# Kernel tuning notes

Hardware: AMD Instinct MI355X
Metric: run time of the kernel (lower is better)

The kernel has to match this reference:

```python
"""One sandwich-normalised hybrid decoder layer.

Token mixing: one combined input projection feeds two parallel mixers on the same normalised input:
  A) native sparse attention (compressed / top-k selected blocks / sliding window, gated), 8 heads x 64
  B) RWKV-7 time mixing (data-dependent decay, delta-rule vector-valued state), 8 heads x 64
Each branch is projected to D_MODEL, the two are merged by per-channel sigmoid gates, then one output projection.
Channel mixing: dense SwiGLU FFN. RMSNorm before and after every sub-layer.

Inputs : x (BATCH, SEQ, D_MODEL) float32; per-layer weights stacked on a leading DEPTH axis.
Output : (BATCH, SEQ, D_MODEL)
"""
import jax, jax.numpy as jnp
from jax import lax

D_MODEL = 1024
BATCH = 4
SEQ = 8192
DEPTH = 1

NSA_HEADS = 8
NSA_KV_GROUPS = 2
HEAD_DIM = 64
NSA_WIDTH = NSA_HEADS * HEAD_DIM
KV_WIDTH = NSA_KV_GROUPS * HEAD_DIM
CMP_LEN = 32
CMP_STRIDE = 16
CMP_HIDDEN = 256
SLC_LEN = 64
SLC_TOPK = 16
WINDOW = 512
Q_BLOCK = 128
ROPE_THETA = 10000.0
RWKV_HEADS = 8
RWKV_HEAD = 64
RWKV_WIDTH = RWKV_HEADS * RWKV_HEAD
DECAY_LORA = 32
AAA_LORA = 32
GATE_LORA = 96
LNX_EPS = 64e-5
D_FF = ((-(-8 * D_MODEL // 3) + 255) // 256) * 256
NORM_EPS = 1e-6
BIG = 1e30

SPLIT_SIZES = (NSA_WIDTH, KV_WIDTH, KV_WIDTH, KV_WIDTH, KV_WIDTH, KV_WIDTH, KV_WIDTH, 3 * NSA_HEADS,
               RWKV_WIDTH, RWKV_WIDTH, RWKV_WIDTH, DECAY_LORA, AAA_LORA, GATE_LORA, 2 * D_MODEL)
IN_COLS = sum(SPLIT_SIZES)


def _split_points():
    pts, acc = [], 0
    for s in SPLIT_SIZES[:-1]:
        acc += s
        pts.append(acc)
    return pts


def rms_norm(x, g):
    xf = x.astype(jnp.float32)
    y = xf * lax.rsqrt(jnp.mean(xf * xf, axis=-1, keepdims=True) + NORM_EPS)
    return (y * g.astype(jnp.float32)).astype(x.dtype)


def rope_tables(n, dim):
    inv = 1.0 / (ROPE_THETA ** (jnp.arange(0, dim, 2, dtype=jnp.float32) / dim))
    ang = jnp.arange(n, dtype=jnp.float32)[:, None] * inv[None, :]
    return jnp.cos(ang), jnp.sin(ang)


def apply_rope(x, cos, sin):
    x1, x2 = jnp.split(x.astype(jnp.float32), 2, axis=-1)
    c, s = cos[None, :, None, :], sin[None, :, None, :]
    return jnp.concatenate([x1 * c - x2 * s, x1 * s + x2 * c], axis=-1).astype(x.dtype)


def token_shift(z, mu):
    prev = jnp.pad(z, ((0, 0), (1, 0), (0, 0)))[:, :-1]
    return z + (prev - z) * mu


def masked_softmax(s, mask):
    s = jnp.where(mask, s.astype(jnp.float32), -BIG)
    return jnp.where(mask, jax.nn.softmax(s, axis=-1), 0.0)


def compress(z, pe, w1, b1, w2):
    bsz, seq, groups, dim = z.shape
    n_cmp = (seq - CMP_LEN) // CMP_STRIDE + 1
    idx = jnp.arange(n_cmp)[:, None] * CMP_STRIDE + jnp.arange(CMP_LEN)[None, :]
    blk = z[:, idx] + pe[None, None, :, None, :]
    blk = blk.transpose(0, 1, 3, 2, 4).reshape(bsz, n_cmp, groups, CMP_LEN * dim)
    return jax.nn.gelu(blk @ w1 + b1) @ w2


def nsa_attention(q, k_cmp, v_cmp, k_slc, v_slc, k_win, v_win, gate_logits,
                  pe_k, w1_k, b1_k, w2_k, pe_v, w1_v, b1_v, w2_v):
    bsz, seq = q.shape[:2]
    G, R, d = NSA_KV_GROUPS, NSA_HEADS // NSA_KV_GROUPS, HEAD_DIM
    scale = d ** -0.5
    cos, sin = rope_tables(seq, d)

    kc = compress(k_cmp, pe_k, w1_k, b1_k, w2_k)
    vc = compress(v_cmp, pe_v, w1_v, b1_v, w2_v)
    n_cmp = kc.shape[1]
    cmp_start = jnp.arange(n_cmp) * CMP_STRIDE
    cmp_end = cmp_start + CMP_LEN - 1
    n_slc = seq // SLC_LEN
    n_sel = min(SLC_TOPK, n_slc)
    slc_start = jnp.arange(n_slc) * SLC_LEN
    overlap = ((cmp_start[:, None] < slc_start[None, :] + SLC_LEN)
               & (cmp_end[:, None] >= slc_start[None, :])).astype(jnp.float32)

    q_plain = q.reshape(bsz, seq, G, R, d)
    q_rot = apply_rope(q, cos, sin).reshape(bsz, seq, G, R, d)
    k_slc_blk = apply_rope(k_slc, cos, sin).reshape(bsz, n_slc, SLC_LEN, G, d).transpose(0, 3, 1, 2, 4)
    v_slc_blk = v_slc.reshape(bsz, n_slc, SLC_LEN, G, d).transpose(0, 3, 1, 2, 4)
    pad = ((0, 0), (WINDOW, 0), (0, 0), (0, 0))
    k_win_pad = jnp.pad(apply_rope(k_win, cos, sin), pad)
    v_win_pad = jnp.pad(v_win, pad)
    gate = jax.nn.sigmoid(gate_logits).reshape(bsz, seq, 3, G, R)

    b_ix = jnp.arange(bsz)[:, None, None, None]
    g_ix = jnp.arange(G)[None, :, None, None]
    blk_ids = jnp.arange(n_slc)
    in_blk = jnp.arange(SLC_LEN)
    win_off = jnp.arange(WINDOW + Q_BLOCK) - WINDOW

    def query_block(i):
        q0 = i * Q_BLOCK
        t = q0 + jnp.arange(Q_BLOCK)
        qp = lax.dynamic_slice_in_dim(q_plain, q0, Q_BLOCK, 1)
        qr = lax.dynamic_slice_in_dim(q_rot, q0, Q_BLOCK, 1)
        gb = lax.dynamic_slice_in_dim(gate, q0, Q_BLOCK, 1)

        s_c = jnp.einsum('bqgrd,bngd->bgrqn', qp, kc) * scale
        p_c = masked_softmax(s_c, cmp_end[None, :] <= t[:, None])
        o_c = jnp.einsum('bgrqn,bngd->bqgrd', p_c.astype(vc.dtype), vc)

        imp = jnp.einsum('bgrqn,nj->bgqj', p_c, overlap)
        cur = (t // SLC_LEN)[:, None]
        imp = jnp.where(blk_ids[None, :] > cur, -BIG, imp)
        imp = jnp.where((blk_ids[None, :] == 0) | (blk_ids[None, :] == cur), BIG, imp)
        _, sel = lax.top_k(imp, n_sel)

        k_sel = k_slc_blk[b_ix, g_ix, sel].reshape(bsz, G, Q_BLOCK, n_sel * SLC_LEN, d)
        v_sel = v_slc_blk[b_ix, g_ix, sel].reshape(bsz, G, Q_BLOCK, n_sel * SLC_LEN, d)
        pos = (sel[..., None] * SLC_LEN + in_blk).reshape(bsz, G, Q_BLOCK, n_sel * SLC_LEN)
        s_s = jnp.einsum('bqgrd,bgqkd->bgrqk', qr, k_sel) * scale
        p_s = masked_softmax(s_s, (pos <= t[:, None])[:, :, None])
        o_s = jnp.einsum('bgrqk,bgqkd->bqgrd', p_s.astype(v_sel.dtype), v_sel)

        k_w = lax.dynamic_slice_in_dim(k_win_pad, q0, WINDOW + Q_BLOCK, 1)
        v_w = lax.dynamic_slice_in_dim(v_win_pad, q0, WINDOW + Q_BLOCK, 1)
        kpos = q0 + win_off
        m_w = ((kpos[None, :] <= t[:, None]) & (kpos[None, :] > t[:, None] - WINDOW)
               & (kpos[None, :] >= 0))
        s_w = jnp.einsum('bqgrd,bkgd->bgrqk', qr, k_w) * scale
        p_w = masked_softmax(s_w, m_w)
        o_w = jnp.einsum('bgrqk,bkgd->bqgrd', p_w.astype(v_w.dtype), v_w)

        o = (gb[:, :, 0, :, :, None] * o_c + gb[:, :, 1, :, :, None] * o_s
             + gb[:, :, 2, :, :, None] * o_w)
        return o.reshape(bsz, Q_BLOCK, NSA_WIDTH)

    out = lax.map(query_block, jnp.arange(seq // Q_BLOCK))
    return out.transpose(1, 0, 2, 3).reshape(bsz, seq, NSA_WIDTH)


def rwkv7_time_mix(r, k, v, w_lo, a_lo, g_lo, mu_r, mu_k, mu_v, mu_w, mu_a, mu_g,
                   w0, w_w2, a0, w_a2, w_g2, k_k, k_a, r_k, lnx_w, lnx_b):
    out_dtype = r.dtype
    bsz, seq, _ = r.shape
    H, N = RWKV_HEADS, RWKV_HEAD
    f32 = jnp.float32
    r = token_shift(r, mu_r).astype(f32)
    k = token_shift(k, mu_k).astype(f32)
    v = token_shift(v, mu_v).astype(f32)
    w_lo = token_shift(w_lo, mu_w)
    a_lo = token_shift(a_lo, mu_a)
    g_lo = token_shift(g_lo, mu_g)

    w_log = -jax.nn.softplus(-(w0 + jnp.tanh(w_lo) @ w_w2).astype(f32)) - 0.5
    decay = jnp.exp(-jnp.exp(w_log))
    a = jax.nn.sigmoid((a0 + a_lo @ w_a2).astype(f32))
    g = jax.nn.sigmoid(g_lo) @ w_g2

    kk = (k * k_k).reshape(bsz, seq, H, N)
    kk = kk / jnp.maximum(jnp.sqrt(jnp.sum(kk * kk, axis=-1, keepdims=True)), 1e-12)
    k = k * (1.0 + (a - 1.0) * k_a)

    def heads(z):
        return z.reshape(bsz, seq, H, N).transpose(1, 0, 2, 3)

    xs = (heads(r), heads(decay), heads(k), heads(v), kk.transpose(1, 0, 2, 3), heads(a))

    def step(state, inp):
        r_t, w_t, k_t, v_t, kk_t, a_t = inp
        s_kk = jnp.einsum('bhij,bhj->bhi', state, kk_t)
        state = (state * w_t[:, :, None, :] - s_kk[..., None] * (kk_t * a_t)[:, :, None, :]
                 + v_t[..., None] * k_t[:, :, None, :])
        return state, jnp.einsum('bhij,bhj->bhi', state, r_t)

    _, y = lax.scan(step, jnp.zeros((bsz, H, N, N), f32), xs)
    y = y.transpose(1, 0, 2, 3)
    mean = jnp.mean(y, axis=-1, keepdims=True)
    var = jnp.mean(jnp.square(y - mean), axis=-1, keepdims=True)
    y = ((y - mean) * lax.rsqrt(var + LNX_EPS)).reshape(bsz, seq, H * N) * lnx_w + lnx_b
    rh, kh, vh = r.reshape(bsz, seq, H, N), k.reshape(bsz, seq, H, N), v.reshape(bsz, seq, H, N)
    bonus = (jnp.sum(rh * kh * r_k, axis=-1, keepdims=True) * vh).reshape(bsz, seq, H * N)
    return ((y + bonus) * g).astype(out_dtype)


def hybrid_layer(x, norm1_pre, norm1_post, w_in,
                 cmp_pe_k, cmp_w1_k, cmp_b1_k, cmp_w2_k, cmp_pe_v, cmp_w1_v, cmp_b1_v, cmp_w2_v,
                 mu_r, mu_k, mu_v, mu_w, mu_a, mu_g, w0, w_w2, a0, w_a2, w_g2,
                 k_k, k_a, r_k, lnx_w, lnx_b, w_branch_a, w_branch_b, w_out,
                 norm2_pre, norm2_post, w_gate, w_up, w_down):
    bsz, seq, _ = x.shape
    h = rms_norm(x, norm1_pre)
    z = h @ w_in
    (q, kc, vc, ks, vs, kw, vw, nsa_g, r, k, v, w_lo, a_lo, g_lo, merge_g) = jnp.split(
        z, _split_points(), axis=-1)

    def kvh(t):
        return t.reshape(bsz, seq, NSA_KV_GROUPS, HEAD_DIM)

    o_a = nsa_attention(q.reshape(bsz, seq, NSA_HEADS, HEAD_DIM), kvh(kc), kvh(vc), kvh(ks), kvh(vs),
                        kvh(kw), kvh(vw), nsa_g,
                        cmp_pe_k, cmp_w1_k, cmp_b1_k, cmp_w2_k, cmp_pe_v, cmp_w1_v, cmp_b1_v, cmp_w2_v)
    o_b = rwkv7_time_mix(r, k, v, w_lo, a_lo, g_lo, mu_r, mu_k, mu_v, mu_w, mu_a, mu_g,
                         w0, w_w2, a0, w_a2, w_g2, k_k, k_a, r_k, lnx_w, lnx_b)

    gate_a, gate_b = jnp.split(jax.nn.sigmoid(merge_g), 2, axis=-1)
    mixed = (gate_a * (o_a @ w_branch_a) + gate_b * (o_b @ w_branch_b)) @ w_out
    x = x + rms_norm(mixed, norm1_post)

    h2 = rms_norm(x, norm2_pre)
    f = (jax.nn.silu(h2 @ w_gate) * (h2 @ w_up)) @ w_down
    return x + rms_norm(f, norm2_post)


def setup_inputs(seed: int = 0) -> dict:
    key = jax.random.key(seed)
    ks = iter(jax.random.split(key, 40))
    f32 = jnp.float32

    def nrm(shape, scale):
        return scale * jax.random.normal(next(ks), shape, f32)

    def unif(shape, lo, hi):
        return jax.random.uniform(next(ks), shape, f32, lo, hi)

    L = DEPTH
    return {
        'x': jax.random.normal(next(ks), (BATCH, SEQ, D_MODEL), f32),
        'norm1_pre': 1.0 + nrm((L, D_MODEL), 0.05),
        'norm1_post': 1.0 + nrm((L, D_MODEL), 0.05),
        'w_in': nrm((L, D_MODEL, IN_COLS), D_MODEL ** -0.5),
        'cmp_pe_k': nrm((L, CMP_LEN, HEAD_DIM), 0.1),
        'cmp_w1_k': nrm((L, CMP_LEN * HEAD_DIM, CMP_HIDDEN), (CMP_LEN * HEAD_DIM) ** -0.5),
        'cmp_b1_k': nrm((L, CMP_HIDDEN), 0.01),
        'cmp_w2_k': nrm((L, CMP_HIDDEN, HEAD_DIM), 2.0 * CMP_HIDDEN ** -0.5),
        'cmp_pe_v': nrm((L, CMP_LEN, HEAD_DIM), 0.1),
        'cmp_w1_v': nrm((L, CMP_LEN * HEAD_DIM, CMP_HIDDEN), (CMP_LEN * HEAD_DIM) ** -0.5),
        'cmp_b1_v': nrm((L, CMP_HIDDEN), 0.01),
        'cmp_w2_v': nrm((L, CMP_HIDDEN, HEAD_DIM), 2.0 * CMP_HIDDEN ** -0.5),
        'mu_r': unif((L, RWKV_WIDTH), 0.0, 1.0),
        'mu_k': unif((L, RWKV_WIDTH), 0.0, 1.0),
        'mu_v': unif((L, RWKV_WIDTH), 0.0, 1.0),
        'mu_w': unif((L, DECAY_LORA), 0.0, 1.0),
        'mu_a': unif((L, AAA_LORA), 0.0, 1.0),
        'mu_g': unif((L, GATE_LORA), 0.0, 1.0),
        'w0': unif((L, RWKV_WIDTH), -3.0, 0.5),
        'w_w2': nrm((L, DECAY_LORA, RWKV_WIDTH), 0.1),
        'a0': nrm((L, RWKV_WIDTH), 0.1),
        'w_a2': nrm((L, AAA_LORA, RWKV_WIDTH), 0.1),
        'w_g2': nrm((L, GATE_LORA, RWKV_WIDTH), GATE_LORA ** -0.5),
        'k_k': 0.85 + nrm((L, RWKV_WIDTH), 0.02),
        'k_a': 1.0 + nrm((L, RWKV_WIDTH), 0.02),
        'r_k': nrm((L, RWKV_HEADS, RWKV_HEAD), 0.1),
        'lnx_w': 1.0 + nrm((L, RWKV_WIDTH), 0.05),
        'lnx_b': nrm((L, RWKV_WIDTH), 0.01),
        'w_branch_a': nrm((L, NSA_WIDTH, D_MODEL), NSA_WIDTH ** -0.5),
        'w_branch_b': nrm((L, RWKV_WIDTH, D_MODEL), RWKV_WIDTH ** -0.5),
        'w_out': nrm((L, D_MODEL, D_MODEL), D_MODEL ** -0.5),
        'norm2_pre': 1.0 + nrm((L, D_MODEL), 0.05),
        'norm2_post': 1.0 + nrm((L, D_MODEL), 0.05),
        'w_gate': nrm((L, D_MODEL, D_FF), D_MODEL ** -0.5),
        'w_up': nrm((L, D_MODEL, D_FF), D_MODEL ** -0.5),
        'w_down': nrm((L, D_FF, D_MODEL), D_FF ** -0.5),
    }


def reference(x, norm1_pre, norm1_post, w_in,
              cmp_pe_k, cmp_w1_k, cmp_b1_k, cmp_w2_k, cmp_pe_v, cmp_w1_v, cmp_b1_v, cmp_w2_v,
              mu_r, mu_k, mu_v, mu_w, mu_a, mu_g, w0, w_w2, a0, w_a2, w_g2,
              k_k, k_a, r_k, lnx_w, lnx_b, w_branch_a, w_branch_b, w_out,
              norm2_pre, norm2_post, w_gate, w_up, w_down):
    layer_params = (norm1_pre, norm1_post, w_in,
                    cmp_pe_k, cmp_w1_k, cmp_b1_k, cmp_w2_k, cmp_pe_v, cmp_w1_v, cmp_b1_v, cmp_w2_v,
                    mu_r, mu_k, mu_v, mu_w, mu_a, mu_g, w0, w_w2, a0, w_a2, w_g2,
                    k_k, k_a, r_k, lnx_w, lnx_b, w_branch_a, w_branch_b, w_out,
                    norm2_pre, norm2_post, w_gate, w_up, w_down)
    for layer in range(DEPTH):
        x = hybrid_layer(x, *[p[layer] for p in layer_params])
    return x
```

## Files before the change

kernel.hip:

```cpp
#include <hip/hip_runtime.h>
#include <cstdio>
#include <cstdint>

#define LAS __attribute__((address_space(3)))
#define GAS __attribute__((address_space(1)))
typedef unsigned short bf16_t;
typedef short bf16x8 __attribute__((ext_vector_type(8)));
typedef short bf16x4 __attribute__((ext_vector_type(4)));
typedef float f32x4 __attribute__((ext_vector_type(4)));
typedef float f32x2 __attribute__((ext_vector_type(2)));
typedef unsigned u32x4 __attribute__((ext_vector_type(4)));
typedef unsigned u32x2 __attribute__((ext_vector_type(2)));
typedef __bf16 bf16x2_t __attribute__((ext_vector_type(2)));

constexpr int BATCH = 4, SEQ = 8192, DM = 1024, NTOK = BATCH * SEQ;
constexpr int DFF = 2816;
constexpr int ZP = 2560;
constexpr int C_Q = 0, C_KC = 512, C_VC = 640, C_R = 768, C_K = 1280, C_V = 1792,
              C_WLO = 2304, C_ALO = 2336, C_GLO = 2368, C_NG = 2464;
constexpr float QSCALE = 0.125f * 1.4426950408889634f;
constexpr float LOG2E = 1.4426950408889634f;

__device__ __forceinline__ unsigned cvtpk(float lo, float hi) { f32x2 v = {lo, hi}; bf16x2_t b = __builtin_convertvector(v, bf16x2_t); return __builtin_bit_cast(unsigned, b); }
__device__ __forceinline__ bf16_t f2bf(float f) { return (bf16_t)(cvtpk(f, 0.f) & 0xffffu); }
__device__ __forceinline__ float bf2f(bf16_t h) { return __builtin_bit_cast(float, ((unsigned)h) << 16); }
__device__ __forceinline__ float bflo(unsigned w) { return __builtin_bit_cast(float, w << 16); }
__device__ __forceinline__ float bfhi(unsigned w) { return __builtin_bit_cast(float, w & 0xffff0000u); }
__device__ __forceinline__ float fast_exp2(float x) { return __builtin_amdgcn_exp2f(x); }
__device__ __forceinline__ float frcp(float x) { return __builtin_amdgcn_rcpf(x); }
__device__ __forceinline__ float sigmoidf_(float x) { return frcp(1.0f + __expf(-x)); }

namespace pg8 {
constexpr int BM = 256, BK = 64, HALF = 128, HTB = HALF * BK * 2, STAGE_BYTES = 8 * HTB, NXCD = 8, WGM = 8;
__host__ __device__ __forceinline__ int lds_byte(int r, int c) { const int st = (r >> 4) * 2 + (c >> 5), rr = r & 15, cc = c & 31, ob = rr * 64 + cc * 2; return st * 1024 + (ob ^ (((ob >> 9) & 1) << 5)); }
__host__ __device__ __forceinline__ void stage_rc(int b, int& R, int& C) { const int st = b / 1024, sb = b % 1024, swz = sb ^ (((sb >> 9) & 1) << 5); R = (st >> 1) * 16 + swz / 64; C = (st & 1) * 32 + (swz % 64) / 2; }
__host__ __device__ __forceinline__ int perm32(int rho) { const int n = rho >> 4, i = rho & 15; return 8 * (i >> 2) + 4 * n + (i & 3); }

struct Unit { int pm, pn; const char* a; const char* b; int part; };
struct Gemm { int K; int lda; unsigned kstepA; int unused_; };

struct StaticOrder {
    int nM, nN, nwg, G, c; const char* A; const char* Bt; size_t tstepA, tstepB;
    __device__ void init(const void* A_, const void* Bt_, int M, int N, int K, int lda, int G_, int c_) { nM = M / BM; nN = N / BM; nwg = nM * nN; G = G_; c = c_; A = (const char*)A_; Bt = (const char*)Bt_; tstepA = (size_t)BM * lda * 2; tstepB = (size_t)BM * K * 2; }
    __device__ bool next(int i, Unit& u) const {
        const long L = (long)i * G + c; if (L >= nwg) return false;
        int wgid = (int)L; { const int q = nwg / NXCD, r = nwg % NXCD, xcd = wgid % NXCD, off = wgid / NXCD; wgid = (xcd < r ? xcd * (q + 1) : r * (q + 1) + (xcd - r) * q) + off; }
        const int nig = WGM * nN, gid = wgid / nig, fm = gid * WGM, gsz = (nM - fm) < WGM ? (nM - fm) : WGM;
        u.pm = fm + ((wgid % nig) % gsz); u.pn = (wgid % nig) / gsz; u.a = A + (size_t)u.pm * tstepA; u.b = Bt + (size_t)u.pn * tstepB; u.part = 1; return true;
    }
};
struct TwoPartOrder {
    StaticOrder S; size_t a2off, b2off;
    __device__ bool next(int i, Unit& u) const { if (!S.next(i >> 1, u)) return false; u.part = i & 1; if (i & 1) { u.a += a2off; u.b += b2off; } return true; }
};

template <class Epi, class Sched>
__device__ __forceinline__ void gemm_phase(LAS unsigned char* lds, const Gemm g, const Sched& S, const Epi& E) {
    int tid_ = threadIdx.x; asm volatile("" : "+v"(tid_));
    const int tid = tid_, wid = __builtin_amdgcn_readfirstlane(tid >> 6), lane = tid & 63, wr = wid >> 2, wc = wid & 3, fr = lane & 15, fq = lane >> 4;
    const int K = g.K, nt = K / BK;
    unsigned voffA[2], voffB[2];
#pragma unroll
    for (int i = 0; i < 2; ++i) { int R, C; stage_rc(tid * 16 + i * 8192, R, C); const int Rb = Epi::PERM ? ((R & ~31) + perm32(R & 31)) : R;
        voffA[i] = (unsigned)(R * g.lda + C) * 2u; voffB[i] = (unsigned)(Rb * K + C) * 2u; }
    const size_t kstepA = (size_t)g.kstepA, kstepB = (size_t)(BK * 2);
    const size_t hstepA = (size_t)HALF * g.lda * 2, hstepB = (size_t)HALF * K * 2;
    const unsigned ldsw = (unsigned)wid * 1024u;
    const int aoff = lds_byte(wr * 64 + fr, fq * 8), boff = lds_byte(wc * 32 + fr, fq * 8);
#define PG8_SA(b, h) (((b) * 2 + (h)) * HTB)
#define PG8_SB(b, h) ((4 + (b) * 2 + (h)) * HTB)
#define PG8_STAGE(bufoff, gbase, voff) do { _Pragma("unroll") for (int _i = 0; _i < 2; ++_i) \
        __builtin_amdgcn_global_load_lds((const unsigned*)((const char*)(gbase) + (voff)[_i]), (LAS unsigned*)(lds + (bufoff) + ldsw + _i * 8192), 16, 0, 0); } while (0)
#define PG8_LDA(dst, b, h) do { _Pragma("unroll") for (int m = 0; m < 4; ++m) _Pragma("unroll") for (int k = 0; k < 2; ++k) dst[m][k] = *(const LAS bf16x8*)(lds + PG8_SA(b, h) + aoff + m * 2048 + k * 1024); } while (0)
#define PG8_LDB(dst, b, h) do { _Pragma("unroll") for (int n = 0; n < 2; ++n) _Pragma("unroll") for (int k = 0; k < 2; ++k) dst[n][k] = *(const LAS bf16x8*)(lds + PG8_SB(b, h) + boff + n * 2048 + k * 1024); } while (0)
#define PG8_MMA(ai, bj, At, Bt) do { __builtin_amdgcn_s_setprio(1); _Pragma("unroll") for (int m = 0; m < 4; ++m) _Pragma("unroll") for (int n = 0; n < 2; ++n) _Pragma("unroll") for (int k = 0; k < 2; ++k) \
        acc[ai][bj][m][n] = __builtin_amdgcn_mfma_f32_16x16x32_bf16(Bt[n][k], At[m][k], acc[ai][bj][m][n], 0, 0, 0); __builtin_amdgcn_s_setprio(0); } while (0)
#define PG8_WAIT_V(n) asm volatile("s_waitcnt vmcnt(" #n ")" ::: "memory")
#define PG8_WAIT_L(n) asm volatile("s_waitcnt lgkmcnt(" #n ")" ::: "memory")
#define PG8_BAR __builtin_amdgcn_s_barrier()
#define PG8_SCHED __builtin_amdgcn_sched_barrier(0)
    Unit cur, nxt; int ui = 0;
    if (!S.next(0, cur)) return;
    f32x4 acc[2][2][4][2];
#pragma unroll
    for (int a = 0; a < 2; ++a)
#pragma unroll
        for (int b = 0; b < 2; ++b)
#pragma unroll
            for (int m = 0; m < 4; ++m)
#pragma unroll
                for (int n = 0; n < 2; ++n) acc[a][b][m][n] = (f32x4){0.f, 0.f, 0.f, 0.f};
    bf16x8 At[4][2], B0[2][2], B1[2][2];
    const char* cA = cur.a; const char* cB = cur.b;
    PG8_STAGE(PG8_SB(0, 0), cB, voffB); PG8_STAGE(PG8_SB(0, 1), cB + hstepB, voffB); PG8_STAGE(PG8_SA(0, 0), cA, voffA); PG8_STAGE(PG8_SA(0, 1), cA + hstepA, voffA);
    if (wr == 1) PG8_BAR;
    PG8_WAIT_V(2); PG8_BAR;
    PG8_STAGE(PG8_SB(1, 0), cB + kstepB, voffB); PG8_STAGE(PG8_SA(1, 0), cA + kstepA, voffA); PG8_STAGE(PG8_SB(1, 1), cB + hstepB + kstepB, voffB);
    PG8_WAIT_V(6); PG8_BAR;
    for (;;) {
        const bool has_next = S.next(ui + 1, nxt);
        const char* nA = has_next ? nxt.a : cA; const char* nB = has_next ? nxt.b : cB;
        for (int t = 0; t < nt; t += 2) {
            const bool last = (t == nt - 2);
            const char* a1 = cA + (size_t)(t + 1) * kstepA;
            const char* a2 = last ? nA : cA + (size_t)(t + 2) * kstepA; const char* b2 = last ? nB : cB + (size_t)(t + 2) * kstepB;
            const char* a3 = a2 + kstepA; const char* b3 = b2 + kstepB;
            PG8_LDB(B0, 0, 0); PG8_LDB(B1, 0, 1); PG8_SCHED; PG8_LDA(At, 0, 0); PG8_STAGE(PG8_SA(1, 1), a1 + hstepA, voffA);
            PG8_WAIT_V(8); PG8_WAIT_L(0); PG8_BAR; PG8_MMA(0, 0, At, B0); PG8_MMA(0, 1, At, B1); PG8_BAR; PG8_SCHED;
            PG8_LDA(At, 0, 1); PG8_STAGE(PG8_SB(0, 0), b2, voffB); PG8_STAGE(PG8_SB(0, 1), b2 + hstepB, voffB); PG8_STAGE(PG8_SA(0, 0), a2, voffA);
            PG8_WAIT_V(8); PG8_WAIT_L(0); PG8_BAR; PG8_MMA(1, 0, At, B0); PG8_MMA(1, 1, At, B1); PG8_BAR; PG8_SCHED;
            PG8_LDB(B0, 1, 0); PG8_LDB(B1, 1, 1); PG8_SCHED; PG8_LDA(At, 1, 0); PG8_STAGE(PG8_SA(0, 1), a2 + hstepA, voffA);
            PG8_WAIT_V(8); PG8_WAIT_L(0); PG8_BAR; PG8_MMA(0, 0, At, B0); PG8_MMA(0, 1, At, B1); PG8_BAR; PG8_SCHED;
            PG8_LDA(At, 1, 1); PG8_STAGE(PG8_SB(1, 0), b3, voffB); PG8_STAGE(PG8_SB(1, 1), b3 + hstepB, voffB); PG8_STAGE(PG8_SA(1, 0), a3, voffA);
            PG8_WAIT_V(8); PG8_WAIT_L(0); PG8_BAR; PG8_MMA(1, 0, At, B0); PG8_MMA(1, 1, At, B1); PG8_BAR; PG8_SCHED;
        }
        if (wr == 0) PG8_BAR;
        const bool midpart = Epi::TWO_PART && (cur.part == 0);
        if (midpart) E.mid(acc, cur, wr, wc, fr, fq); else E(acc, cur, wr, wc, fr, fq);
        if (!has_next) break;
        if (!midpart) {
#pragma unroll
        for (int a = 0; a < 2; ++a)
#pragma unroll
            for (int b = 0; b < 2; ++b)
#pragma unroll
                for (int m = 0; m < 4; ++m)
#pragma unroll
                    for (int n = 0; n < 2; ++n) acc[a][b][m][n] = (f32x4){0.f, 0.f, 0.f, 0.f};
        }
        cur = nxt; cA = nA; cB = nB; ++ui;
        if (wr == 1) PG8_BAR;
    }
    PG8_WAIT_V(0);
    PG8_BAR;
#undef PG8_SA
#undef PG8_SB
#undef PG8_STAGE
#undef PG8_LDA
#undef PG8_LDB
#undef PG8_MMA
#undef PG8_WAIT_V
#undef PG8_WAIT_L
#undef PG8_BAR
#undef PG8_SCHED
}
}

typedef f32x4 AccT[2][2][4][2];

__device__ __forceinline__ int vt_keypos(int t) { const int u = (t >> 2) & 15; return (t & ~63) | ((((u & 8) | ((u & 3) << 1) | ((u >> 2) & 1))) << 2) | (t & 3); }
struct EpiZ {
    static constexpr bool PERM = true, TWO_PART = false;
    __device__ __forceinline__ void mid(AccT& acc, const pg8::Unit& u, int wr, int wc, int fr, int fq) const {}
    bf16_t* ZA; bf16_t* MG; bf16_t* QR; bf16_t* VST; bf16_t* VWT; bf16_t* KSB; bf16_t* KWB; const float* rope;
    __device__ __forceinline__ void operator()(const AccT& acc, const pg8::Unit& u, int wr, int wc, int fr, int fq) const {
        const int pn = u.pn, row0 = u.pm * 256 + wr * 64 + fr, cin = wc * 32 + 8 * fq, c8 = 4 * (wc & 1) + fq;
#pragma unroll
        for (int ai = 0; ai < 2; ++ai)
#pragma unroll
            for (int m = 0; m < 4; ++m) {
                const int row = row0 + ai * 128 + m * 16, t = row & (SEQ - 1);
#pragma unroll
                for (int bj = 0; bj < 2; ++bj) {
                    f32x4 v0 = acc[ai][bj][m][0], v1 = acc[ai][bj][m][1];
                    const int c = pn * 256 + bj * 128 + cin;
                    const bool isq = pn < 2, iskv = (pn == 3 || pn == 4);
                    if (isq || (iskv && bj == 0)) {
                        if (isq) { v0 = v0 * QSCALE; v1 = v1 * QSCALE; u32x4 w; w.x = cvtpk(v0[0], v0[1]); w.y = cvtpk(v0[2], v0[3]); w.z = cvtpk(v1[0], v1[1]); w.w = cvtpk(v1[2], v1[3]);
                            *(u32x4*)(ZA + (size_t)row * ZP + c) = w; }
                        const float* rp = rope + ((size_t)t * 32 + 4 * c8) * 2; const f32x4 r0 = *(const f32x4*)rp, r1 = *(const f32x4*)(rp + 4);
                        f32x4 o1, o2;
                        o1[0] = v0[0] * r0[0] - v1[0] * r0[1]; o2[0] = v0[0] * r0[1] + v1[0] * r0[0];
                        o1[1] = v0[1] * r0[2] - v1[1] * r0[3]; o2[1] = v0[1] * r0[3] + v1[1] * r0[2];
                        o1[2] = v0[2] * r1[0] - v1[2] * r1[1]; o2[2] = v0[2] * r1[1] + v1[2] * r1[0];
                        o1[3] = v0[3] * r1[2] - v1[3] * r1[3]; o2[3] = v0[3] * r1[3] + v1[3] * r1[2];
                        u32x4 w; w.x = cvtpk(o1[0], o1[1]); w.y = cvtpk(o1[2], o1[3]); w.z = cvtpk(o2[0], o2[1]); w.w = cvtpk(o2[2], o2[3]);
                        if (isq) *(u32x4*)(QR + (size_t)row * 512 + c) = w;
                        else { bf16_t* KB = (pn == 3) ? KSB : KWB; *(u32x4*)(KB + (((size_t)((row >> 13) * 2 + (wc >> 1)) * SEQ + t) * 64 + 32 * (wc & 1) + 8 * fq)) = w; }
                    } else if (iskv) {
                        bf16_t* VT = (pn == 3) ? VST : VWT; const int gg = wc >> 1, d0 = 32 * (wc & 1) + 8 * fq, b = row >> 13;
                        bf16_t* base = VT + ((((size_t)(b * 2 + gg) * 128 + (t >> 6)) * 64 + d0) * 64) + (vt_keypos(t) & 63);
#pragma unroll
                        for (int e = 0; e < 4; ++e) { base[e * 64] = f2bf(v0[e]); base[(4 + e) * 64] = f2bf(v1[e]); }
                    } else {
                        u32x4 w; w.x = cvtpk(v0[0], v0[1]); w.y = cvtpk(v0[2], v0[3]); w.z = cvtpk(v1[0], v1[1]); w.w = cvtpk(v1[2], v1[3]);
                        if (pn < 12) *(u32x4*)(ZA + (size_t)row * ZP + ((pn >= 5) ? c - 512 : c)) = w; else *(u32x4*)(MG + (size_t)row * 2048 + (c - 3072)) = w;
                    }
                }
            }
    }
};
__device__ __forceinline__ float gelu_tanh(float x) { const float u = 0.7978845608028654f * (x + 0.044715f * x * x * x); const float e = fast_exp2(u * (2.0f * LOG2E)); const float th = 1.0f - 2.0f * frcp(e + 1.0f); return 0.5f * x * (1.0f + th); }
struct EpiCmp {
    static constexpr bool PERM = true, TWO_PART = false;
    __device__ __forceinline__ void mid(AccT& acc, const pg8::Unit& u, int wr, int wc, int fr, int fq) const {}
    bf16_t* H; const float* b1p;
    __device__ __forceinline__ void operator()(const AccT& acc, const pg8::Unit& u, int wr, int wc, int fr, int fq) const {
        const int kv = u.pm >> 4, rt = u.pm & 15; const int row0 = rt * 256 + wr * 64 + fr;
#pragma unroll
        for (int bj = 0; bj < 2; ++bj) { const int c = bj * 128 + wc * 32 + 8 * fq; const f32x4 ba = *(const f32x4*)(b1p + kv * 256 + c), bb = *(const f32x4*)(b1p + kv * 256 + c + 4);
#pragma unroll
            for (int ai = 0; ai < 2; ++ai)
#pragma unroll
                for (int m = 0; m < 4; ++m) { const int row = row0 + ai * 128 + m * 16; const f32x4 v0 = acc[ai][bj][m][0] + ba, v1 = acc[ai][bj][m][1] + bb;
                    u32x4 w; w.x = cvtpk(gelu_tanh(v0[0]), gelu_tanh(v0[1])); w.y = cvtpk(gelu_tanh(v0[2]), gelu_tanh(v0[3])); w.z = cvtpk(gelu_tanh(v1[0]), gelu_tanh(v1[1])); w.w = cvtpk(gelu_tanh(v1[2]), gelu_tanh(v1[3]));
                    *(u32x4*)(H + ((size_t)kv * 4096 + row) * 256 + c) = w; } }
    }
};
struct EpiMerge {
    static constexpr bool PERM = true, TWO_PART = true;
    const bf16_t* MG; bf16_t* MIXP;
    static __device__ __forceinline__ void ratio4(f32x4& r, unsigned a0, unsigned a1, unsigned b0, unsigned b1) {
        r[0] = (1.f + __expf(-bflo(b0))) * frcp(1.f + __expf(-bflo(a0))); r[1] = (1.f + __expf(-bfhi(b0))) * frcp(1.f + __expf(-bfhi(a0)));
        r[2] = (1.f + __expf(-bflo(b1))) * frcp(1.f + __expf(-bflo(a1))); r[3] = (1.f + __expf(-bfhi(b1))) * frcp(1.f + __expf(-bfhi(a1))); }
    __device__ __forceinline__ void mid(AccT& acc, const pg8::Unit& u, int wr, int wc, int fr, int fq) const {
        const unsigned off0 = (unsigned)(u.pm * 256 + wr * 64 + fr) * 4096u + (unsigned)(u.pn * 256 + wc * 32 + 8 * fq) * 2u;
        const char* mg = (const char*)MG;
        u32x4 ga[2][2], gb[2][2];
#define EM_LOAD(BUF, GRP) do { _Pragma("unroll") for (int bj = 0; bj < 2; ++bj) { const unsigned off = off0 + (unsigned)((((GRP) >> 2) * 128 + ((GRP) & 3) * 16)) * 4096u + (unsigned)(bj * 256); \
            ga[BUF][bj] = *(const u32x4*)(mg + off); gb[BUF][bj] = *(const u32x4*)(mg + off + 2048u); } } while (0)
        EM_LOAD(0, 0);
#pragma unroll
        for (int grp = 0; grp < 8; ++grp) { const int ai = grp >> 2, m = grp & 3, cb = grp & 1;
            if (grp + 1 < 8) EM_LOAD((grp + 1) & 1, grp + 1);
#pragma unroll
            for (int bj = 0; bj < 2; ++bj) { f32x4 r0, r1; ratio4(r0, ga[cb][bj].x, ga[cb][bj].y, gb[cb][bj].x, gb[cb][bj].y); ratio4(r1, ga[cb][bj].z, ga[cb][bj].w, gb[cb][bj].z, gb[cb][bj].w);
                acc[ai][bj][m][0] = acc[ai][bj][m][0] * r0; acc[ai][bj][m][1] = acc[ai][bj][m][1] * r1; }
            asm volatile("" ::: "memory"); }
#undef EM_LOAD
    }
    __device__ __forceinline__ void operator()(const AccT& acc, const pg8::Unit& u, int wr, int wc, int fr, int fq) const {
        const int row0 = u.pm * 256 + wr * 64 + fr, c0 = u.pn * 256 + wc * 32 + 8 * fq;
#pragma unroll
        for (int ai = 0; ai < 2; ++ai)
#pragma unroll
            for (int m = 0; m < 4; ++m) { const int row = row0 + ai * 128 + m * 16;
#pragma unroll
                for (int bj = 0; bj < 2; ++bj) { const int c = c0 + bj * 128; const u32x4 gw = *(const u32x4*)(MG + (size_t)row * 2048 + 1024 + c); const f32x4 a = acc[ai][bj][m][0], b2 = acc[ai][bj][m][1];
                    u32x4 w; w.x = cvtpk(a[0] * sigmoidf_(bflo(gw.x)), a[1] * sigmoidf_(bfhi(gw.x))); w.y = cvtpk(a[2] * sigmoidf_(bflo(gw.y)), a[3] * sigmoidf_(bfhi(gw.y)));
                    w.z = cvtpk(b2[0] * sigmoidf_(bflo(gw.z)), b2[1] * sigmoidf_(bfhi(gw.z))); w.w = cvtpk(b2[2] * sigmoidf_(bflo(gw.w)), b2[3] * sigmoidf_(bfhi(gw.w)));
                    *(u32x4*)(MIXP + (size_t)row * 1024 + c) = w; } }
    }
};
struct EpiBf16Plain {
    static constexpr bool PERM = true, TWO_PART = false;
    bf16_t* O; int ldc;
    __device__ __forceinline__ void mid(AccT& acc, const pg8::Unit& u, int wr, int wc, int fr, int fq) const {}
    __device__ __forceinline__ void operator()(const AccT& acc, const pg8::Unit& u, int wr, int wc, int fr, int fq) const {
        const int row0 = u.pm * 256 + wr * 64 + fr, c0 = u.pn * 256 + wc * 32 + 8 * fq;
#pragma unroll
        for (int ai = 0; ai < 2; ++ai)
#pragma unroll
            for (int m = 0; m < 4; ++m) { const int row = row0 + ai * 128 + m * 16;
#pragma unroll
                for (int bj = 0; bj < 2; ++bj) { const f32x4 v0 = acc[ai][bj][m][0], v1 = acc[ai][bj][m][1];
                    u32x4 w; w.x = cvtpk(v0[0], v0[1]); w.y = cvtpk(v0[2], v0[3]); w.z = cvtpk(v1[0], v1[1]); w.w = cvtpk(v1[2], v1[3]);
                    *(u32x4*)(O + (size_t)row * ldc + c0 + bj * 128) = w; } }
    }
};
struct EpiSwiGLU {
    static constexpr bool PERM = true, TWO_PART = false;
    __device__ __forceinline__ void mid(AccT& acc, const pg8::Unit& u, int wr, int wc, int fr, int fq) const {}
    bf16_t* ACT;
    __device__ __forceinline__ void operator()(const AccT& acc, const pg8::Unit& u, int wr, int wc, int fr, int fq) const {
        const int row0 = u.pm * 256 + wr * 64 + fr, c = u.pn * 128 + wc * 32 + 8 * fq;
#pragma unroll
        for (int ai = 0; ai < 2; ++ai)
#pragma unroll
            for (int m = 0; m < 4; ++m) { const int row = row0 + ai * 128 + m * 16; float o[8];
#pragma unroll
                for (int n = 0; n < 2; ++n)
#pragma unroll
                    for (int e = 0; e < 4; ++e) { const float gt = acc[ai][0][m][n][e], up = acc[ai][1][m][n][e]; o[n * 4 + e] = gt * sigmoidf_(gt) * up; }
                u32x4 w; w.x = cvtpk(o[0], o[1]); w.y = cvtpk(o[2], o[3]); w.z = cvtpk(o[4], o[5]); w.w = cvtpk(o[6], o[7]);
                *(u32x4*)(ACT + (size_t)row * DFF + c) = w; }
    }
};
struct CmpOrder {
    int c; const bf16_t* ZA; const bf16_t* W1kT; const bf16_t* W1vT;
    __device__ bool next(int i, pg8::Unit& u) const {
        if (i > 0 || c >= 32) return false;
        u.pm = c; u.pn = 0; const int kv = c >> 4, bg = (c >> 1) & 7, nt2 = c & 1, b = bg >> 1, gg = bg & 1;
        u.a = (const char*)(ZA + ((size_t)(b * SEQ + 16 * 256 * nt2)) * ZP + C_KC + kv * 128 + gg * 64);
        u.b = (const char*)(kv ? W1vT : W1kT); u.part = 1; return true;
    }
};

constexpr size_t MiB = 1u << 20;
constexpr size_t WS_CTL = 0, CTL_ZERO_BYTES = 64 * 1024;
constexpr size_t WS_WIN = 1 * MiB;
constexpr size_t WS_WA = 11 * MiB;
constexpr size_t WS_WB = 12 * MiB;
constexpr size_t WS_WOUT = 13 * MiB;
constexpr size_t WS_WGU = 15 * MiB;
constexpr size_t WS_WD = 26 * MiB;
constexpr size_t WS_W1K = 32 * MiB;
constexpr size_t WS_W1V = 33 * MiB;
constexpr size_t WS_ROPE = 34 * MiB;
constexpr size_t WS_B1P = 36 * MiB;
constexpr size_t WS_W2W = 36 * MiB + 65536;
constexpr size_t WS_W2A = WS_W2W + 32768, WS_WGT = WS_W2A + 32768;
constexpr size_t WS_BON = 37 * MiB;
constexpr size_t WS_XN = 40 * MiB;
constexpr size_t WS_ZA = 104 * MiB;
constexpr size_t WS_KSB = 264 * MiB, WS_KWB = 272 * MiB;
constexpr size_t WS_MG = 296 * MiB;
constexpr size_t WS_QR = 424 * MiB;
constexpr size_t WS_VST = 456 * MiB;
constexpr size_t WS_VWT = 464 * MiB;
constexpr size_t WS_KC = 472 * MiB;
constexpr size_t WS_VCT = 473 * MiB;
constexpr size_t WS_HID = 474 * MiB;
constexpr size_t WS_AA = 478 * MiB;
constexpr size_t WS_END = 512 * MiB;
constexpr int CW_BAR = 1024;
constexpr int CW_Q_POST = 768, CW_SCAN_DONE = 832;
constexpr int CW_Q_CHUNK = 5120, CW_Q_NSA = 128;

constexpr int RING_BYTES = 131072, LDSCTL_OFF = RING_BYTES, MISC_OFF = LDSCTL_OFF + 320, LDS_BYTES = 147456, NWAVES = 8;

typedef GAS unsigned gu32;
#define RLX_AGENT __ATOMIC_RELAXED, __HIP_MEMORY_SCOPE_AGENT
#define LDS_WAIT() asm volatile("s_waitcnt lgkmcnt(0)" ::: "memory")
#define VM_WAIT() asm volatile("s_waitcnt vmcnt(0)" ::: "memory")

#define XB_TMO      128
#define XB_XCNT(j)  (256  + 64 * (j))
#define XB_XSUB(j)  (1280 + 64 * (j))
#define XB_XGEN(j)  (2304 + 64 * (j))
#define XB_TOP      3328
#define XB_TOPGEN   3392
#define XCD_BAR_WORDS 3456
#define XB_SPIN_CAP (1u << 22)
__device__ __forceinline__ unsigned xb_ld(unsigned* p)              { return __hip_atomic_load(p, __ATOMIC_RELAXED, __HIP_MEMORY_SCOPE_AGENT); }
__device__ __forceinline__ unsigned xb_add(unsigned* p, unsigned v) { return __hip_atomic_fetch_add(p, v, __ATOMIC_RELAXED, __HIP_MEMORY_SCOPE_AGENT); }
__device__ __forceinline__ unsigned xb_xcc_id() { return (unsigned)__builtin_amdgcn_s_getreg((3 << 11) | 20) & 0xFu; }
#define XB_SPIN(cond, bar) do { unsigned _sp = 0; while (cond) { __builtin_amdgcn_s_sleep(1); \
    if ((++_sp & 255u) == 0u) { if (xb_ld(&(bar)[XB_TMO])) break; if (_sp > XB_SPIN_CAP) { atomicAdd(&(bar)[XB_TMO], 1u); break; } } } } while (0)
struct XcdBarrier { unsigned* bar; unsigned x; volatile LAS unsigned* st; };
__device__ __forceinline__ XcdBarrier xcd_barrier_post(unsigned* bar, volatile LAS unsigned* st) {
    XcdBarrier b; b.bar = bar; b.x = xb_xcc_id(); b.st = st;
    if (threadIdx.x == 0) (void)xb_add(&bar[XB_XCNT(b.x)], 1u);
    return b;
}
__device__ __forceinline__ void xcd_barrier_complete(unsigned* bar, unsigned x, unsigned& nloc, unsigned& nx) {
    const unsigned G = gridDim.x * gridDim.y * gridDim.z;
    unsigned sum, cnt, mine, sp = 0u;
    for (;;) {
        sum = 0u; cnt = 0u; mine = 0u;
#pragma unroll
        for (unsigned j = 0; j < 16; ++j) { const unsigned c = xb_ld(&bar[XB_XCNT(j)]); sum += c; cnt += (c > 0u) ? 1u : 0u; mine = (j == x) ? c : mine; }
        if (sum == G) break;
        __builtin_amdgcn_s_sleep(1);
        if ((++sp & 255u) == 0u) { if (xb_ld(&bar[XB_TMO])) break; if (sp > XB_SPIN_CAP) { atomicAdd(&bar[XB_TMO], 1u); break; } }
    }
    nloc = mine > 0u ? mine : 1u; nx = cnt > 0u ? cnt : 1u;
}
__device__ __forceinline__ void xcd_barrier(const XcdBarrier& b) {
    asm volatile("s_waitcnt vmcnt(0)" ::: "memory");
    __syncthreads();
    if (threadIdx.x == 0) {
        unsigned* bar = b.bar;
        __builtin_amdgcn_s_waitcnt(0);
        unsigned nloc = b.st[0], nx = b.st[1];
        if (nloc == 0u) { xcd_barrier_complete(bar, b.x, nloc, nx); b.st[0] = nloc; b.st[1] = nx; }
        const unsigned old = xb_add(&bar[XB_XSUB(b.x)], 1u);
        const unsigned gen = old / nloc;
        if (old + 1u == (gen + 1u) * nloc) {
            __builtin_amdgcn_fence(__ATOMIC_RELEASE, "agent");
            asm volatile("s_waitcnt vmcnt(0)" ::: "memory");
            const unsigned og = xb_add(&bar[XB_TOP], 1u);
            const unsigned tg = og / nx;
            if (og + 1u == (tg + 1u) * nx) xb_add(&bar[XB_TOPGEN], 1u);
            else XB_SPIN(xb_ld(&bar[XB_TOPGEN]) == tg, bar);
            __builtin_amdgcn_fence(__ATOMIC_ACQUIRE, "agent");
            xb_add(&bar[XB_XGEN(b.x)], 1u);
            asm volatile("s_waitcnt vmcnt(0)" ::: "memory");
        } else {
            XB_SPIN(xb_ld(&bar[XB_XGEN(b.x)]) == gen, bar);
            __builtin_amdgcn_fence(__ATOMIC_ACQUIRE, "agent");
            asm volatile("s_waitcnt vmcnt(0)" ::: "memory");
        }
    }
    __syncthreads();
}

struct Args { const float* in[36]; float* out; unsigned char* ws; };
struct Frame {
    const Args& A;
    LAS unsigned char* lds; volatile LAS unsigned* MISC; unsigned* ctl;
    int tid, lane, wave, vcu, G, gw, NGW, z; GAS unsigned char* wsb;
};
#define PHASE_FRAME(F, F0) Frame F = F0; asm volatile("" : "+v"(F.tid), "+v"(F.lane), "+s"(F.wave), "+s"(F.z), "+s"(F.wsb), "+s"(F.gw), "+s"(F.vcu))
enum { I_X = 0, I_N1PRE, I_N1POST, I_WIN, I_PEK, I_W1K, I_B1K, I_W2K, I_PEV, I_W1V, I_B1V, I_W2V, I_MUR, I_MUK, I_MUV, I_MUW, I_MUA, I_MUG, I_W0, I_WW2, I_A0, I_WA2, I_WG2,
       I_KK, I_KA, I_RK, I_LNXW, I_LNXB, I_WBA, I_WBB, I_WOUT, I_N2PRE, I_N2POST, I_WGATE, I_WUP, I_WDOWN };

__device__ __forceinline__ float wave_sum(float v) {
#pragma unroll
    for (int o = 1; o < 64; o <<= 1) v += __shfl_xor(v, o);
    return v;
}
__device__ __forceinline__ float dpp_sum(float v) {
    int x = __builtin_bit_cast(int, v);
#define DPP_ADD(ctrl, rm) { const int t_ = __builtin_amdgcn_update_dpp(0, x, ctrl, rm, 0xF, false); x = __builtin_bit_cast(int, __builtin_bit_cast(float, x) + __builtin_bit_cast(float, t_)); }
    DPP_ADD(0xB1, 0xF) DPP_ADD(0x4E, 0xF) DPP_ADD(0x141, 0xF) DPP_ADD(0x140, 0xF) DPP_ADD(0x142, 0xA) DPP_ADD(0x143, 0xC)
#undef DPP_ADD
    return __builtin_bit_cast(float, __builtin_amdgcn_readlane(x, 63));
}

__device__ __forceinline__ int rope_perm64(int pp) { const int c8 = pp >> 3, e = pp & 7; return (e < 4) ? 4 * c8 + e : 32 + 4 * c8 + (e - 4); }
__device__ __forceinline__ int zcol_src(int p) {
    if (p < 512) return (p & ~63) + rope_perm64(p & 63);
    if (p < 768) return p;
    if (p < 896) return 768 + ((p - 768) & ~63) + rope_perm64((p - 768) & 63);
    if (p < 1024) return p;
    if (p < 1152) return 1024 + ((p - 1024) & ~63) + rope_perm64((p - 1024) & 63);
    if (p < 1280) return p;
    if (p < 2816) return 1304 + (p - 1280);
    if (p < 2976) return 2840 + (p - 2816);
    if (p < 3000) return 1280 + (p - 2976);
    if (p < 3072) return -1;
    return 3000 + (p - 3072);
}
template <class Src>
__device__ __forceinline__ void transpose_item(const Src& src, int ldw, bf16_t* WT, int ldk, LAS float* scr, int kb, int nb, int lane) {
    const int k0 = 64 * kb, n0 = 32 * nb, kr = lane >> 3, nq = lane & 7;
    const float* cp = src(n0 + 4 * nq);
    f32x4 v[8];
#pragma unroll
    for (int i = 0; i < 8; ++i) v[i] = cp ? *(const f32x4*)(cp + (size_t)(k0 + 8 * i + kr) * ldw) : (f32x4){0.f, 0.f, 0.f, 0.f};
#pragma unroll
    for (int i = 0; i < 8; ++i) { LAS float* d = scr + (8 * i + kr) * 33 + 4 * nq; d[0] = v[i][0]; d[1] = v[i][1]; d[2] = v[i][2]; d[3] = v[i][3]; }
    LDS_WAIT(); asm volatile("" ::: "memory");
    const int c = lane & 7;
#pragma unroll
    for (int j = 0; j < 4; ++j) { const int n = (lane >> 3) + 8 * j; const LAS float* s = scr + (8 * c) * 33 + n;
        u32x4 o; o.x = cvtpk(s[0 * 33], s[1 * 33]); o.y = cvtpk(s[2 * 33], s[3 * 33]); o.z = cvtpk(s[4 * 33], s[5 * 33]); o.w = cvtpk(s[6 * 33], s[7 * 33]);
        *(u32x4*)(WT + (size_t)(n0 + n) * ldk + k0 + 8 * c) = o; }
    LDS_WAIT(); asm volatile("" ::: "memory");
}

__device__ __forceinline__ void p0_prologue(Frame& F0) {
    PHASE_FRAME(F, F0);
    LAS float* scr = (LAS float*)(F.lds + F.wave * 16384);
    const int gw = F.gw, NGW = F.NGW, lane = F.lane;
    constexpr int I_IN = 16 * 160, I_A = 8 * 32, I_O = 16 * 32, I_GU = 16 * 176, I_D = 44 * 32, I_1 = 32 * 8;
    constexpr int NITEMS = I_IN + 2 * I_A + I_O + I_GU + I_D + 2 * I_1;
    for (int it = gw; it < NITEMS; it += NGW) {
        int r = it;
        if (r < I_IN) { const float* W = F.A.in[(I_WIN) + F.z]; transpose_item([&](int n) -> const float* { const int s = zcol_src(n); return s < 0 ? nullptr : W + s; }, 5048, ((bf16_t*)(F.wsb + WS_WIN)), 1024, scr, r / 160, r % 160, lane); continue; } r -= I_IN;
        if (r < I_A) { const float* W = F.A.in[(I_WBA) + F.z]; transpose_item([&](int n) -> const float* { return W + n; }, 1024, ((bf16_t*)(F.wsb + WS_WA)), 512, scr, r / 32, r % 32, lane); continue; } r -= I_A;
        if (r < I_A) { const float* W = F.A.in[(I_WBB) + F.z]; transpose_item([&](int n) -> const float* { return W + n; }, 1024, ((bf16_t*)(F.wsb + WS_WB)), 512, scr, r / 32, r % 32, lane); continue; } r -= I_A;
        if (r < I_O) { const float* W = F.A.in[(I_WOUT) + F.z]; transpose_item([&](int n) -> const float* { return W + n; }, 1024, ((bf16_t*)(F.wsb + WS_WOUT)), 1024, scr, r / 32, r % 32, lane); continue; } r -= I_O;
        if (r < I_GU) { const float* Wg = F.A.in[(I_WGATE) + F.z]; const float* Wu = F.A.in[(I_WUP) + F.z];
            transpose_item([&](int n) -> const float* { const int tl = n >> 8, w = n & 255; return (w < 128) ? Wg + tl * 128 + w : Wu + tl * 128 + (w - 128); }, DFF, ((bf16_t*)(F.wsb + WS_WGU)), 1024, scr, r / 176, r % 176, lane); continue; } r -= I_GU;
        if (r < I_D) { const float* W = F.A.in[(I_WDOWN) + F.z]; transpose_item([&](int n) -> const float* { return W + n; }, 1024, ((bf16_t*)(F.wsb + WS_WD)), DFF, scr, r / 32, r % 32, lane); continue; } r -= I_D;
        if (r < I_1) { const float* W = F.A.in[(I_W1K) + F.z]; transpose_item([&](int n) -> const float* { return W + n; }, 256, ((bf16_t*)(F.wsb + WS_W1K)), 2048, scr, r / 8, r % 8, lane); continue; } r -= I_1;
        { const float* W = F.A.in[(I_W1V) + F.z]; transpose_item([&](int n) -> const float* { return W + n; }, 256, ((bf16_t*)(F.wsb + WS_W1V)), 2048, scr, r / 8, r % 8, lane); }
    }
    { const float* gp = F.A.in[(I_N1PRE) + F.z];
      f32x4 gv[4];
#pragma unroll
      for (int j = 0; j < 4; ++j) gv[j] = ((const f32x4*)gp)[lane + 64 * j];
      for (int m = gw; m < NTOK; m += 4 * NGW) {
        f32x4 v[4][4]; float ss[4];
#pragma unroll
        for (int q = 0; q < 4; ++q) { const f32x4* xr = (const f32x4*)(F.A.in[(I_X) + F.z] + (size_t)(m + q * NGW) * DM) + lane;
#pragma unroll
            for (int j = 0; j < 4; ++j) v[q][j] = xr[64 * j]; }
#pragma unroll
        for (int q = 0; q < 4; ++q) { float s = 0.f;
#pragma unroll
            for (int j = 0; j < 4; ++j) s += (v[q][j].x * v[q][j].x + v[q][j].y * v[q][j].y) + (v[q][j].z * v[q][j].z + v[q][j].w * v[q][j].w);
            ss[q] = __builtin_amdgcn_rsqf(wave_sum(s) * (1.f / DM) + 1e-6f); }
#pragma unroll
        for (int q = 0; q < 4; ++q) { u32x2* o8 = (u32x2*)(((bf16_t*)(F.wsb + WS_XN)) + (size_t)(m + q * NGW) * DM) + lane; const float rs = ss[q];
#pragma unroll
            for (int j = 0; j < 4; ++j) { u32x2 w; w.x = cvtpk(v[q][j].x * rs * gv[j].x, v[q][j].y * rs * gv[j].y); w.y = cvtpk(v[q][j].z * rs * gv[j].z, v[q][j].w * rs * gv[j].w); o8[64 * j] = w; } } } }
    { const int gt = gw * 64 + lane, NT = NGW * 64;
      for (int i = gt; i < SEQ * 32; i += NT) { const int t = i >> 5, f = i & 31; const float inv = 1.0f / powf(10000.0f, (float)(2 * f) / 64.0f); const float ang = (float)t * inv; float sn, cs; sincosf(ang, &sn, &cs); ((float*)(F.wsb + WS_ROPE))[2 * i] = cs; ((float*)(F.wsb + WS_ROPE))[2 * i + 1] = sn; } }
    { const int gt = gw * 64 + lane, NT = NGW * 64;
      for (int i = gt; i < 512 * 32; i += NT) { const int cch = i >> 5, r = i & 31; ((bf16_t*)(F.wsb + WS_W2W))[i] = f2bf(F.A.in[(I_WW2) + F.z][(size_t)r * 512 + cch]); ((bf16_t*)(F.wsb + WS_W2A))[i] = f2bf(F.A.in[(I_WA2) + F.z][(size_t)r * 512 + cch]); }
      for (int i = gt; i < 512 * 96; i += NT) { const int cch = i / 96, r = i % 96; ((bf16_t*)(F.wsb + WS_WGT))[i] = f2bf(F.A.in[(I_WG2) + F.z][(size_t)r * 512 + cch]); } }
    for (int o = gw; o < 512; o += NGW) { const int kv = o >> 8, j = o & 255; const float* pe = F.A.in[(kv ? I_PEV : I_PEK) + F.z]; const float* w1 = F.A.in[(kv ? I_W1V : I_W1K) + F.z]; float s = 0.f;
#pragma unroll
        for (int i = 0; i < 32; ++i) { const int k = lane + 64 * i; s += pe[k] * w1[(size_t)k * 256 + j]; }
        s = wave_sum(s); if (lane == 0) ((float*)(F.wsb + WS_B1P))[o] = s + F.A.in[(kv ? I_B1V : I_B1K) + F.z][j]; }
}

__device__ __forceinline__ void cmp_stage2(Frame& F0, int unit) {
    PHASE_FRAME(F, F0);
    const int lane = F.lane;
    for (int r_ = F.wave; r_ < 256; r_ += NWAVES) {
        const int kv = unit >> 4, m = (unit & 15) * 256 + r_, bg = m >> 9, n = m & 511;
        const float* w2 = F.A.in[(kv ? I_W2V : I_W2K) + F.z]; const int dcol = kv ? lane : rope_perm64(lane);
        const bf16_t* h = ((bf16_t*)(F.wsb + WS_HID)) + ((size_t)kv * 4096 + m) * 256; float s = 0.f;
        const unsigned hv0 = ((const unsigned*)h)[lane], hv1 = ((const unsigned*)h)[64 + lane];
#pragma unroll 8
        for (int j = 0; j < 64; ++j) { const unsigned a = __shfl(hv0, j), b = __shfl(hv1, j);
            s += bflo(a) * w2[(size_t)(2 * j) * 64 + dcol] + bfhi(a) * w2[(size_t)(2 * j + 1) * 64 + dcol] + bflo(b) * w2[(size_t)(128 + 2 * j) * 64 + dcol] + bfhi(b) * w2[(size_t)(129 + 2 * j) * 64 + dcol]; }
        if (n == 511) s = 0.f;
        if (kv == 0) ((bf16_t*)(F.wsb + WS_KC))[((size_t)bg * 512 + n) * 64 + lane] = f2bf(s); else ((bf16_t*)(F.wsb + WS_VCT))[((size_t)bg * 64 + lane) * 512 + vt_keypos(n)] = f2bf(s);
    }
}

__device__ __forceinline__ void rwkv_prep(Frame& F0) {
    PHASE_FRAME(F, F0);
    const int lane = F.lane, c0 = lane * 8;
    const float* ww2 = F.A.in[(I_WW2) + F.z]; const float* wa2 = F.A.in[(I_WA2) + F.z];
    for (int it = F.gw; it < NTOK / 4; it += F.NGW) {
        const int t0 = it * 4; float val[4];
#pragma unroll
        for (int q = 0; q < 4; ++q) { const int t = t0 + q; const float z = bf2f(((bf16_t*)(F.wsb + WS_ZA))[(size_t)t * ZP + C_WLO + lane]); const float zp = (t & (SEQ - 1)) ? bf2f(((bf16_t*)(F.wsb + WS_ZA))[(size_t)(t - 1) * ZP + C_WLO + lane]) : 0.f;
            const float mu = (lane < 32) ? F.A.in[(I_MUW) + F.z][lane] : F.A.in[(I_MUA) + F.z][lane - 32]; const float v = z + (zp - z) * mu; val[q] = (lane < 32) ? tanhf(v) : v; }
        float aw[4][8], aa[4][8];
#pragma unroll
        for (int q = 0; q < 4; ++q)
#pragma unroll
            for (int e = 0; e < 8; ++e) { aw[q][e] = 0.f; aa[q][e] = 0.f; }
#pragma unroll 4
        for (int i = 0; i < 32; ++i) {
            const f32x4 w0a = *(const f32x4*)(ww2 + (size_t)i * 512 + c0), w0b = *(const f32x4*)(ww2 + (size_t)i * 512 + c0 + 4);
            const f32x4 w1a = *(const f32x4*)(wa2 + (size_t)i * 512 + c0), w1b = *(const f32x4*)(wa2 + (size_t)i * 512 + c0 + 4);
#pragma unroll
            for (int q = 0; q < 4; ++q) { const float wv = __shfl(val[q], i), av = __shfl(val[q], 32 + i);
#pragma unroll
                for (int e = 0; e < 4; ++e) { aw[q][e] += wv * w0a[e]; aw[q][4 + e] += wv * w0b[e]; aa[q][e] += av * w1a[e]; aa[q][4 + e] += av * w1b[e]; } }
        }
        const f32x4 w0v0 = *(const f32x4*)(F.A.in[(I_W0) + F.z] + c0), w0v1 = *(const f32x4*)(F.A.in[(I_W0) + F.z] + c0 + 4), a0v0 = *(const f32x4*)(F.A.in[(I_A0) + F.z] + c0), a0v1 = *(const f32x4*)(F.A.in[(I_A0) + F.z] + c0 + 4);
#pragma unroll
        for (int q = 0; q < 4; ++q) { const int t = t0 + q; float lw[8]; unsigned ap[4];
#pragma unroll
            for (int e = 0; e < 8; ++e) { const float wl = ((e < 4) ? w0v0[e & 3] : w0v1[e & 3]) + aw[q][e];
                const float nx = -wl; const float sp = fmaxf(nx, 0.f) + log1pf(expf(-fabsf(nx)));
                lw[e] = -expf(-sp - 0.5f) * LOG2E; }
            *(f32x4*)(((float*)(F.wsb + WS_XN)) + (size_t)t * 512 + c0) = (f32x4){lw[0], lw[1], lw[2], lw[3]}; *(f32x4*)(((float*)(F.wsb + WS_XN)) + (size_t)t * 512 + c0 + 4) = (f32x4){lw[4], lw[5], lw[6], lw[7]};
#pragma unroll
            for (int e = 0; e < 4; ++e) { const float x0 = ((2 * e < 4) ? a0v0[(2 * e) & 3] : a0v1[(2 * e) & 3]) + aa[q][2 * e], x1 = ((2 * e + 1 < 4) ? a0v0[(2 * e + 1) & 3] : a0v1[(2 * e + 1) & 3]) + aa[q][2 * e + 1];
                ap[e] = cvtpk(sigmoidf_(x0), sigmoidf_(x1)); }
            *(u32x4*)(((bf16_t*)(F.wsb + WS_AA)) + (size_t)t * 512 + c0) = (u32x4){ap[0], ap[1], ap[2], ap[3]};
        }
    }
}

#define LDS_BAR() do { asm volatile("s_waitcnt lgkmcnt(0)" ::: "memory"); __builtin_amdgcn_s_barrier(); asm volatile("" ::: "memory"); } while (0)
#define LDS_SPIN_GE(PTR, TGT) do { while ((unsigned)__builtin_amdgcn_readfirstlane((int)*(volatile LAS unsigned*)(PTR)) < (unsigned)(TGT)) __builtin_amdgcn_s_sleep(1); asm volatile("" ::: "memory"); } while (0)
#define LDS_SIGNAL(LANE, PTR) do { asm volatile("s_waitcnt lgkmcnt(0)" ::: "memory"); if ((LANE) == 0) __hip_atomic_fetch_add((LAS unsigned*)(PTR), 1u, __ATOMIC_RELAXED, __HIP_MEMORY_SCOPE_WORKGROUP); asm volatile("" ::: "memory"); } while (0)
__device__ __forceinline__ int nsa_off(int row, int chunk) { return row * 128 + ((chunk ^ ((row >> 1) & 7)) << 4); }
constexpr int CP = 72, SLOT = 8192;
constexpr int L_ATR = 0, L_XA = 1 * SLOT, L_RTR = 3 * SLOT, L_XB = 4 * SLOT, L_BTR = 4 * SLOT, L_KTR = 5 * SLOT, L_BHC = 6 * SLOT, L_KCC = 7 * SLOT, L_VC = 8 * SLOT,
              L_PAR = 9 * SLOT, L_PAC = 10 * SLOT, L_PBC = 11 * SLOT, L_PBR = L_ATR, L_MBR = 12 * SLOT, L_SEG = 13 * SLOT + 1024, L_GC = L_SEG + 2048;
constexpr int CH_GT = 0, CH_WY = 8192, CH_HT = 16384, CH_Y0 = 24576, CH_BYTES = 32768;
__device__ __forceinline__ bf16x8 ldfrag(LAS unsigned char* L, int buf, int row0, int ks, int c, int g) { return *(const LAS bf16x8*)(L + buf + nsa_off(row0 + c, 4 * ks + g)); }
__device__ __forceinline__ void store_T(LAS unsigned char* L, int buf, int m0, int n0, const f32x4 v, int c, int g) { u32x2 w; w.x = cvtpk(v[0], v[1]); w.y = cvtpk(v[2], v[3]); *(LAS u32x2*)(L + buf + nsa_off(n0 + c, (m0 >> 3) + (g >> 1)) + 8 * (g & 1)) = w; }
__device__ __forceinline__ void store_R(LAS unsigned char* L, int buf, int m0, int n0, const f32x4 v, int c, int g) {
#pragma unroll
    for (int r = 0; r < 4; ++r) *(LAS bf16_t*)(L + buf + nsa_off(m0 + 4 * g + r, (n0 + c) >> 3) + 2 * ((n0 + c) & 7)) = f2bf(v[r]); }
__device__ __forceinline__ f32x4 ld_c4(LAS unsigned char* L, int buf, int row, int col0) { const u32x2 w = *(const LAS u32x2*)(L + buf + nsa_off(row, col0 >> 3) + 2 * (col0 & 7)); return (f32x4){bflo(w.x), bfhi(w.x), bflo(w.y), bfhi(w.y)}; }
#define MF16(a, b, cc) __builtin_amdgcn_mfma_f32_16x16x32_bf16(a, b, cc, 0, 0, 0)

__device__ __forceinline__ void rwkv_chunk_phase(Frame& F0, unsigned char* CH) {
    PHASE_FRAME(F, F0);
    const int lane = F.lane, w = F.wave, c = lane & 15, g = lane >> 4, mi = w >> 1, half = w & 1;
    LAS unsigned char* L = F.lds;
    const f32x4 Z4 = (f32x4){0.f, 0.f, 0.f, 0.f};
    LAS int* qslot = (LAS int*)(L + L_SEG + 4096);
    struct ChunkIn { u32x2 wc, wp, ac, ap, gc[3], gp[3]; bf16_t rz[9], kz[9], vz[9]; };
#define CHUNK_LOAD(D, CID) do { const int blk_ = (CID) >> 3, h_ = (CID) & 7, b_ = blk_ >> 7, ch_ = blk_ & 127; \
        { const int t_ = F.tid >> 3, q8_ = F.tid & 7; const size_t tk_ = (size_t)b_ * SEQ + 64 * ch_ + t_; const bool hp_ = (64 * ch_ + t_) != 0; \
          const bf16_t* zr_ = ((bf16_t*)(F.wsb + WS_ZA)) + tk_ * ZP; const bf16_t* zq_ = zr_ - ZP; const u32x2 z0_ = (u32x2){0u, 0u}; \
          D.wc = *(const u32x2*)(zr_ + C_WLO + 4 * q8_); D.wp = hp_ ? *(const u32x2*)(zq_ + C_WLO + 4 * q8_) : z0_; D.ac = *(const u32x2*)(zr_ + C_ALO + 4 * q8_); D.ap = hp_ ? *(const u32x2*)(zq_ + C_ALO + 4 * q8_) : z0_; \
          _Pragma("unroll") for (int k3_ = 0; k3_ < 3; ++k3_) { const int col_ = 12 * q8_ + 4 * k3_; D.gc[k3_] = *(const u32x2*)(zr_ + C_GLO + col_); D.gp[k3_] = hp_ ? *(const u32x2*)(zq_ + C_GLO + col_) : z0_; } } \
        { const int hj_ = h_ * 64 + lane; const size_t tok0_ = (size_t)b_ * SEQ + 64 * ch_ + 8 * w; const bool hp_ = (ch_ != 0) || (w != 0); const bf16_t* za_ = (bf16_t*)(F.wsb + WS_ZA); \
          D.rz[0] = hp_ ? za_[(tok0_ - 1) * ZP + C_R + hj_] : (bf16_t)0; D.kz[0] = hp_ ? za_[(tok0_ - 1) * ZP + C_K + hj_] : (bf16_t)0; D.vz[0] = hp_ ? za_[(tok0_ - 1) * ZP + C_V + hj_] : (bf16_t)0; \
          _Pragma("unroll") for (int s_ = 0; s_ < 8; ++s_) { const size_t tk_ = tok0_ + s_; D.rz[s_ + 1] = za_[tk_ * ZP + C_R + hj_]; D.kz[s_ + 1] = za_[tk_ * ZP + C_K + hj_]; D.vz[s_ + 1] = za_[tk_ * ZP + C_V + hj_]; } } } while (0)
    ChunkIn cin;
    const int hq = F.vcu & 7; unsigned* qhead = F.ctl + CW_Q_CHUNK + 64 * hq; LAS int* qslot2 = (LAS int*)(L + L_SEG + 4096);
    __syncthreads();
    if (F.tid == 0) qslot2[0] = (int)__hip_atomic_fetch_add(qhead, 1u, RLX_AGENT);
    __syncthreads();
    int blk = qslot2[0]; int nticket = 0;
    for (int it_ = 0;; ++it_) {
        if (blk >= 512) break;
        int h = hq; asm volatile("" : "+s"(h));
        CHUNK_LOAD(cin, blk * 8 + h);
        const int b = blk >> 7, chunk = blk & 127, chain = b * 8 + h;
        unsigned char* CB = CH + ((size_t)(chain * 128 + chunk)) * CH_BYTES;
        bf16x8 hbW[2], hbA[2], hbG[2][3]; float hw0[2], ha0[2];
        constexpr int L_TW = 3 * SLOT, L_TA = L_TW + 64 * 80, L_TG = L_TA + 64 * 80, L_LWS = 9 * SLOT, L_AAS = L_LWS + 64 * 65 * 4;
        {
            const int t = F.tid >> 3, q8 = F.tid & 7;
            { const u32x2 cw = cin.wc, pw = cin.wp; const f32x4 mu = *(const f32x4*)(F.A.in[(I_MUW) + F.z] + 4 * q8);
              float v[4]; const float c4[4] = {bflo(cw.x), bfhi(cw.x), bflo(cw.y), bfhi(cw.y)}, p4[4] = {bflo(pw.x), bfhi(pw.x), bflo(pw.y), bfhi(pw.y)};
#pragma unroll
              for (int e = 0; e < 4; ++e) { const float x_ = c4[e] + (p4[e] - c4[e]) * mu[e]; v[e] = 1.0f - 2.0f * frcp(1.0f + __expf(2.0f * x_)); }
              *(LAS u32x2*)(L + L_TW + t * 80 + 8 * q8) = (u32x2){cvtpk(v[0], v[1]), cvtpk(v[2], v[3])}; }
            { const u32x2 cw = cin.ac, pw = cin.ap; const f32x4 mu = *(const f32x4*)(F.A.in[(I_MUA) + F.z] + 4 * q8);
              float v[4]; const float c4[4] = {bflo(cw.x), bfhi(cw.x), bflo(cw.y), bfhi(cw.y)}, p4[4] = {bflo(pw.x), bfhi(pw.x), bflo(pw.y), bfhi(pw.y)};
#pragma unroll
              for (int e = 0; e < 4; ++e) v[e] = c4[e] + (p4[e] - c4[e]) * mu[e];
              *(LAS u32x2*)(L + L_TA + t * 80 + 8 * q8) = (u32x2){cvtpk(v[0], v[1]), cvtpk(v[2], v[3])}; }
#pragma unroll
            for (int k3 = 0; k3 < 3; ++k3) { const int col = 12 * q8 + 4 * k3; const u32x2 cw = cin.gc[k3], pw = cin.gp[k3]; const f32x4 mu = *(const f32x4*)(F.A.in[(I_MUG) + F.z] + col);
              float v[4]; const float c4[4] = {bflo(cw.x), bfhi(cw.x), bflo(cw.y), bfhi(cw.y)}, p4[4] = {bflo(pw.x), bfhi(pw.x), bflo(pw.y), bfhi(pw.y)};
#pragma unroll
              for (int e = 0; e < 4; ++e) v[e] = sigmoidf_(c4[e] + (p4[e] - c4[e]) * mu[e]);
              *(LAS u32x2*)(L + L_TG + t * 208 + 2 * col) = (u32x2){cvtpk(v[0], v[1]), cvtpk(v[2], v[3])}; }
#pragma unroll
        for (int q = 0; q < 2; ++q) { const int hc = h * 64 + 16 * (2 * half + q) + c;
        hbW[q] = *(const bf16x8*)(((bf16_t*)(F.wsb + WS_W2W)) + hc * 32 + 8 * g); hbA[q] = *(const bf16x8*)(((bf16_t*)(F.wsb + WS_W2A)) + hc * 32 + 8 * g);
#pragma unroll
        for (int ks = 0; ks < 3; ++ks) hbG[q][ks] = *(const bf16x8*)(((bf16_t*)(F.wsb + WS_WGT)) + hc * 96 + 32 * ks + 8 * g);
        hw0[q] = F.A.in[(I_W0) + F.z][hc]; ha0[q] = F.A.in[(I_A0) + F.z][hc]; }
            LDS_BAR();
        }
        {
            const bf16x8 aW = *(const LAS bf16x8*)(L + L_TW + (16 * mi + c) * 80 + 16 * g), aA = *(const LAS bf16x8*)(L + L_TA + (16 * mi + c) * 80 + 16 * g);
            bf16x8 aG[3];
#pragma unroll
            for (int ks = 0; ks < 3; ++ks) aG[ks] = *(const LAS bf16x8*)(L + L_TG + (16 * mi + c) * 208 + 64 * ks + 16 * g);
#pragma unroll
            for (int q = 0; q < 2; ++q) { const int ni = 2 * half + q, hc = h * 64 + 16 * ni + c;
                const bf16x8 bW = hbW[q], bA = hbA[q];
                const f32x4 dw = MF16(aW, bW, Z4), da = MF16(aA, bA, Z4);
                f32x4 dg = Z4;
#pragma unroll
                for (int ks = 0; ks < 3; ++ks) dg = MF16(aG[ks], hbG[q][ks], dg);
                const float w0c = hw0[q], a0c = ha0[q];
                bf16_t* gp = ((bf16_t*)(F.wsb + WS_XN)) + ((size_t)b * SEQ + 64 * chunk + 16 * mi + 4 * g) * 1024 + 512 + hc;
#pragma unroll
                for (int r = 0; r < 4; ++r) { const float wl = w0c + dw[r]; const float nx = -wl; const float sp = fmaxf(nx, 0.f) + __logf(1.0f + __expf(-fabsf(nx)));
                    ((LAS float*)(L + L_LWS))[(16 * mi + 4 * g + r) * 65 + 16 * ni + c] = -__expf(-sp - 0.5f) * LOG2E;
                    ((LAS float*)(L + L_AAS))[(16 * mi + 4 * g + r) * 65 + 16 * ni + c] = sigmoidf_(a0c + da[r]);
                    gp[(size_t)r * 1024] = f2bf(dg[r]); } }
            LDS_BAR();
        }
        {
            const int j = lane, seg = w, hj = h * 64 + j; const size_t tok0 = (size_t)b * SEQ + 64 * chunk + 8 * seg;
            const float mur = F.A.in[(I_MUR) + F.z][hj], muk = F.A.in[(I_MUK) + F.z][hj], muv = F.A.in[(I_MUV) + F.z][hj], kkc = F.A.in[(I_KK) + F.z][hj], kac = F.A.in[(I_KA) + F.z][hj], rkc = F.A.in[(I_RK) + F.z][hj];
            float rz[9], kz[9], vz[9], lw[8], aa[8];
            rz[0] = bf2f(cin.rz[0]); kz[0] = bf2f(cin.kz[0]); vz[0] = bf2f(cin.vz[0]);
#pragma unroll
            for (int s = 0; s < 8; ++s) { rz[s + 1] = bf2f(cin.rz[s + 1]); kz[s + 1] = bf2f(cin.kz[s + 1]); vz[s + 1] = bf2f(cin.vz[s + 1]);
                lw[s] = ((LAS float*)(L + L_LWS))[(8 * seg + s) * 65 + j]; aa[s] = ((LAS float*)(L + L_AAS))[(8 * seg + s) * 65 + j]; }
            float cum[8], kk[8], kh[8], rs[8]; float run = 0.f; unsigned vpk[4];
#pragma unroll
            for (int s = 0; s < 8; ++s) { run += lw[s]; cum[s] = run;
                rs[s] = rz[s + 1] + (rz[s] - rz[s + 1]) * mur; const float ks = kz[s + 1] + (kz[s] - kz[s + 1]) * muk;
                const float kq = ks * kkc; const float ssq = dpp_sum(kq * kq); kk[s] = kq * frcp(fmaxf(sqrtf(ssq), 1e-12f));
                kh[s] = ks * (1.0f + (aa[s] - 1.0f) * kac);
                const float bsum = dpp_sum(rs[s] * kh[s] * rkc); if (lane == 0) ((float*)(F.wsb + WS_BON))[(tok0 + s) * 8 + h] = bsum; }
#pragma unroll
            for (int s = 0; s < 4; ++s) { const float v0 = vz[2 * s + 1] + (vz[2 * s] - vz[2 * s + 1]) * muv, v1 = vz[2 * s + 2] + (vz[2 * s + 1] - vz[2 * s + 2]) * muv; vpk[s] = cvtpk(v0, v1); }
            *(LAS u32x4*)(L + L_VC + nsa_off(j, seg)) = (u32x4){vpk[0], vpk[1], vpk[2], vpk[3]};
            ((LAS float*)(L + L_SEG))[seg * 64 + j] = run;
            LDS_BAR();
            float off = 0.f, tot = 0.f;
#pragma unroll
            for (int s = 0; s < 8; ++s) { const float x = ((LAS float*)(L + L_SEG))[s * 64 + j]; tot += x; off += (s < seg) ? x : 0.f; }
            if (seg == 0) ((LAS float*)(L + L_GC))[j] = fast_exp2(tot);
            float at[8], bh[8], kc[8];
#pragma unroll
            for (int s = 0; s < 8; ++s) { const float cs = cum[s] + off; const float ep = fast_exp2(cs), en = fast_exp2(-cs), er = fast_exp2(tot - cs); const int t = 8 * seg + s;
                const float beta = kk[s] * aa[s]; at[s] = kk[s] * fast_exp2(cs - lw[s]); bh[s] = beta * er; kc[s] = kh[s] * er;
                { const int o_ = nsa_off(t, j >> 3) + 2 * (j & 7); *(LAS bf16_t*)(L + L_ATR + o_) = f2bf(at[s]); *(LAS bf16_t*)(L + L_RTR + o_) = f2bf(rs[s] * ep);
                *(LAS bf16_t*)(L + L_BTR + o_) = f2bf(beta * en); *(LAS bf16_t*)(L + L_KTR + o_) = f2bf(kh[s] * en); } }
            *(LAS u32x4*)(L + L_XA + nsa_off(j, seg)) = (u32x4){cvtpk(at[0], at[1]), cvtpk(at[2], at[3]), cvtpk(at[4], at[5]), cvtpk(at[6], at[7])};
            *(LAS u32x4*)(L + L_BHC + nsa_off(j, seg)) = (u32x4){cvtpk(bh[0], bh[1]), cvtpk(bh[2], bh[3]), cvtpk(bh[4], bh[5]), cvtpk(bh[6], bh[7])};
            *(LAS u32x4*)(L + L_KCC + nsa_off(j, seg)) = (u32x4){cvtpk(kc[0], kc[1]), cvtpk(kc[2], kc[3]), cvtpk(kc[4], kc[5]), cvtpk(kc[6], kc[7])};
            LDS_BAR();
        }
        if (F.tid == 0) nticket = (int)__hip_atomic_fetch_add(qhead, 1u, RLX_AGENT);
        f32x4 X[4], Mk[2];
        {
            bf16x8 aA[2]; aA[0] = ldfrag(L, L_ATR, 16 * mi, 0, c, g); aA[1] = ldfrag(L, L_ATR, 16 * mi, 1, c, g);
#pragma unroll
            for (int q = 0; q < 4; ++q) {
                const int bsrc = half ? L_KTR : L_BTR;
                f32x4 t = MF16(aA[0], ldfrag(L, bsrc, 16 * q, 0, c, g), Z4); t = MF16(aA[1], ldfrag(L, bsrc, 16 * q, 1, c, g), t);
#pragma unroll
                for (int r = 0; r < 4; ++r) t[r] = ((16 * q + c) < (16 * mi + 4 * g + r)) ? t[r] : 0.f;
                if (half == 0) { const f32x4 p0 = -t; store_T(L, L_PAC, 16 * mi, 16 * q, p0, c, g); store_R(L, L_PAR, 16 * mi, 16 * q, p0, c, g);
                    X[q] = ld_c4(L, L_XA, 16 * q + c, 16 * mi + 4 * g); }
                else { X[q] = t; store_T(L, L_XA + 8192, 16 * mi, 16 * q, t, c, g); }
            }
            bf16x8 aB[2], aK[2]; aB[0] = ldfrag(L, L_BTR, 16 * mi, 0, c, g); aB[1] = ldfrag(L, L_BTR, 16 * mi, 1, c, g); aK[0] = ldfrag(L, L_KTR, 16 * mi, 0, c, g); aK[1] = ldfrag(L, L_KTR, 16 * mi, 1, c, g);
#pragma unroll
            for (int q = 0; q < 2; ++q) { const int n0 = 16 * (2 * half + q); const bf16x8 bR0 = ldfrag(L, L_RTR, n0, 0, c, g), bR1 = ldfrag(L, L_RTR, n0, 1, c, g);
                f32x4 rb = MF16(aB[0], bR0, Z4); rb = MF16(aB[1], bR1, rb); f32x4 rk = MF16(aK[0], bR0, Z4); rk = MF16(aK[1], bR1, rk);
#pragma unroll
                for (int r = 0; r < 4; ++r) { const bool keep = (16 * mi + 4 * g + r) <= (n0 + c); rb[r] = keep ? rb[r] : 0.f; rk[r] = keep ? rk[r] : 0.f; }
                store_T(L, L_MBR, 16 * mi, n0, rb, c, g); Mk[q] = rk; }
            LDS_BAR();
        }
#pragma unroll
        for (int s = 0; s < 6; ++s) {
            const int Pr = (s & 1) ? L_PBR : L_PAR, Pc = (s & 1) ? L_PBC : L_PAC, Xc = (s & 1) ? L_XB : L_XA;
            const int Prn = (s & 1) ? L_PAR : L_PBR, Pcn = (s & 1) ? L_PAC : L_PBC, Xn = (s & 1) ? L_XA : L_XB;
            const bf16x8 a0 = ldfrag(L, Pr, 16 * mi, 0, c, g), a1 = ldfrag(L, Pr, 16 * mi, 1, c, g);
#pragma unroll
            for (int q = 0; q < 4; ++q) { const int n0 = 16 * (4 * half + q); X[q] = MF16(a0, ldfrag(L, Xc, n0, 0, c, g), X[q]); X[q] = MF16(a1, ldfrag(L, Xc, n0, 1, c, g), X[q]); }
            f32x4 Pn[2];
            if (s < 5) {
#pragma unroll
                for (int q = 0; q < 2; ++q) { const int n0 = 16 * (2 * half + q); Pn[q] = MF16(a0, ldfrag(L, Pc, n0, 0, c, g), Z4); Pn[q] = MF16(a1, ldfrag(L, Pc, n0, 1, c, g), Pn[q]); }
            }
#pragma unroll
            for (int q = 0; q < 4; ++q) store_T(L, Xn, 16 * mi, 16 * (4 * half + q), (s == 5) ? -X[q] : X[q], c, g);
            if (s < 5) {
#pragma unroll
                for (int q = 0; q < 2; ++q) { store_T(L, Pcn, 16 * mi, 16 * (2 * half + q), Pn[q], c, g); store_R(L, Prn, 16 * mi, 16 * (2 * half + q), Pn[q], c, g); }
            }
            LDS_BAR();
        }
        {
            bf16x8 aN1[2], aN2[2]; aN1[0] = ldfrag(L, L_XA, 16 * mi, 0, c, g); aN1[1] = ldfrag(L, L_XA, 16 * mi, 1, c, g); aN2[0] = ldfrag(L, L_XA, 64 + 16 * mi, 0, c, g); aN2[1] = ldfrag(L, L_XA, 64 + 16 * mi, 1, c, g);
#pragma unroll
            for (int q = 0; q < 2; ++q) { const int n0 = 16 * (2 * half + q);
                const bf16x8 bM0 = ldfrag(L, L_MBR, n0, 0, c, g), bM1 = ldfrag(L, L_MBR, n0, 1, c, g), bH0 = ldfrag(L, L_BHC, n0, 0, c, g), bH1 = ldfrag(L, L_BHC, n0, 1, c, g);
                f32x4 wy = ld_c4(L, L_RTR, n0 + c, 16 * mi + 4 * g); wy = MF16(aN1[0], bM0, wy); wy = MF16(aN1[1], bM1, wy);
                { u32x2 ww; ww.x = cvtpk(wy[0], wy[1]); ww.y = cvtpk(wy[2], wy[3]); *(u32x2*)(CB + CH_WY + (((2 * half + q) * 2 + (mi >> 1)) * 64 + lane) * 16 + (mi & 1) * 8) = ww; }
                f32x4 py = Mk[q]; py = MF16(aN2[0], bM0, py); py = MF16(aN2[1], bM1, py); store_T(L, L_PAR, 16 * mi, n0, py, c, g);
                f32x4 gt = MF16(aN1[0], bH0, Z4); gt = MF16(aN1[1], bH1, gt); const float gcv = ((LAS float*)(L + L_GC))[n0 + c];
#pragma unroll
                for (int r = 0; r < 4; ++r) gt[r] += ((16 * mi + 4 * g + r) == (n0 + c)) ? gcv : 0.f;
                { u32x2 ww; ww.x = cvtpk(gt[0], gt[1]); ww.y = cvtpk(gt[2], gt[3]); *(u32x2*)(CB + CH_GT + (((2 * half + q) * 2 + (mi >> 1)) * 64 + lane) * 16 + (mi & 1) * 8) = ww; }
                f32x4 zh = ld_c4(L, L_KCC, n0 + c, 16 * mi + 4 * g); zh = MF16(aN2[0], bH0, zh); zh = MF16(aN2[1], bH1, zh); store_T(L, L_PAC, 16 * mi, n0, zh, c, g); }
            LDS_BAR();
        }
        {
            const bf16x8 aZ0 = ldfrag(L, L_PAC, 16 * mi, 0, c, g), aZ1 = ldfrag(L, L_PAC, 16 * mi, 1, c, g), aP0 = ldfrag(L, L_PAR, 16 * mi, 0, c, g), aP1 = ldfrag(L, L_PAR, 16 * mi, 1, c, g);
#pragma unroll
            for (int q = 0; q < 2; ++q) { const int ni = 2 * half + q; const bf16x8 bV0 = ldfrag(L, L_VC, 16 * ni, 0, c, g), bV1 = ldfrag(L, L_VC, 16 * ni, 1, c, g);
                f32x4 ht = MF16(aZ0, bV0, Z4); ht = MF16(aZ1, bV1, ht); f32x4 y0 = MF16(aP0, bV0, Z4); y0 = MF16(aP1, bV1, y0);
                u32x2 w1; w1.x = cvtpk(ht[0], ht[1]); w1.y = cvtpk(ht[2], ht[3]); *(u32x2*)(CB + CH_HT + ((mi * 4 + ni) * 64 + lane) * 8) = w1;
                u32x2 w2; w2.x = cvtpk(y0[0], y0[1]); w2.y = cvtpk(y0[2], y0[3]); *(u32x2*)(CB + CH_Y0 + ((mi * 4 + ni) * 64 + lane) * 8) = w2; }
            if (F.tid == 0) qslot2[(it_ + 1) & 1] = nticket;
            LDS_BAR();
        }
        blk = qslot2[(it_ + 1) & 1];
    }
#undef CHUNK_LOAD
}
constexpr int SC_SLOT = 32768, SC_CTR = LDS_BYTES - 64;
__device__ __forceinline__ void rwkv_scan_serial(Frame& F0, const unsigned char* CH, int chain) {
    PHASE_FRAME(F, F0);
    const int lane = F.lane, w = F.wave, c = lane & 15, g = lane >> 4, b = chain >> 3, h = chain & 7;
    LAS unsigned char* L = F.lds; LAS unsigned* rdy = (LAS unsigned*)(L + SC_CTR); LAS unsigned* dne = rdy + 4;
    if (F.tid < 8) rdy[F.tid] = 0u;
    LDS_BAR();
    const GAS unsigned char* CB0 = (const GAS unsigned char*)CH + (size_t)chain * 128 * CH_BYTES;
    if (w >= 4) {
        const int j = w - 4; const GAS unsigned char* src = CB0 + j * 8192 + lane * 16;
#define SC_ISSUE(K) do { const int sl_ = (K) & 3; _Pragma("unroll") for (int i_ = 0; i_ < 8; ++i_) \
            __builtin_amdgcn_global_load_lds((const GAS unsigned*)(src + (size_t)(K) * CH_BYTES + i_ * 1024), (LAS unsigned*)(L + sl_ * SC_SLOT + j * 8192 + i_ * 1024), 16, 0, 0); } while (0)
        SC_ISSUE(0); SC_ISSUE(1); SC_ISSUE(2);
#pragma unroll 1
        for (int k = 3; k < 128; ++k) {
            if (k >= 4) LDS_SPIN_GE(dne + (k & 3), 4u * (unsigned)(k >> 2));
            SC_ISSUE(k);
            asm volatile("s_waitcnt vmcnt(24)" ::: "memory"); LDS_SIGNAL(lane, rdy + ((k - 3) & 3));
        }
        asm volatile("s_waitcnt vmcnt(16)" ::: "memory"); LDS_SIGNAL(lane, rdy + (125 & 3));
        asm volatile("s_waitcnt vmcnt(8)" ::: "memory"); LDS_SIGNAL(lane, rdy + (126 & 3));
        asm volatile("s_waitcnt vmcnt(0)" ::: "memory"); LDS_SIGNAL(lane, rdy + (127 & 3));
#undef SC_ISSUE
    } else {
        const int ni = w;
        f32x4 S[4];
#pragma unroll
        for (int m = 0; m < 4; ++m) S[m] = (f32x4){0.f, 0.f, 0.f, 0.f};
#pragma unroll 1
        for (int chunk = 0; chunk < 128; ++chunk) {
            bf16x8 bh[2], bl[2];
#pragma unroll
            for (int ks = 0; ks < 2; ++ks) { u32x4 hw, lwv; const f32x4 s0 = S[2 * ks], s1 = S[2 * ks + 1];
                hw.x = cvtpk(s0[0], s0[1]); hw.y = cvtpk(s0[2], s0[3]); hw.z = cvtpk(s1[0], s1[1]); hw.w = cvtpk(s1[2], s1[3]);
                lwv.x = cvtpk(s0[0] - bflo(hw.x), s0[1] - bfhi(hw.x)); lwv.y = cvtpk(s0[2] - bflo(hw.y), s0[3] - bfhi(hw.y)); lwv.z = cvtpk(s1[0] - bflo(hw.z), s1[1] - bfhi(hw.z)); lwv.w = cvtpk(s1[2] - bflo(hw.w), s1[3] - bfhi(hw.w));
                bh[ks] = __builtin_bit_cast(bf16x8, hw); bl[ks] = __builtin_bit_cast(bf16x8, lwv); }
            const int sl = chunk & 3; LAS unsigned char* CBL = L + sl * SC_SLOT;
            LDS_SPIN_GE(rdy + sl, 4u * (unsigned)((chunk >> 2) + 1));
            u32x4 gt[4][2], wy[4][2]; u32x2 ht[4], y0[4];
#pragma unroll
            for (int m = 0; m < 4; ++m) {
#pragma unroll
                for (int ks = 0; ks < 2; ++ks) { const int off = ((m * 2 + ks) * 64 + lane) * 16; gt[m][ks] = *(const LAS u32x4*)(CBL + CH_GT + off); wy[m][ks] = *(const LAS u32x4*)(CBL + CH_WY + off); }
                ht[m] = *(const LAS u32x2*)(CBL + CH_HT + ((m * 4 + ni) * 64 + lane) * 8); y0[m] = *(const LAS u32x2*)(CBL + CH_Y0 + ((m * 4 + ni) * 64 + lane) * 8); }
            LDS_SIGNAL(lane, dne + sl);
            const size_t tokb = (size_t)b * SEQ + 64 * chunk;
#pragma unroll
            for (int m = 0; m < 4; ++m) {
                f32x4 ns = (f32x4){bflo(ht[m].x), bfhi(ht[m].x), bflo(ht[m].y), bfhi(ht[m].y)};
                f32x4 y = (f32x4){bflo(y0[m].x), bfhi(y0[m].x), bflo(y0[m].y), bfhi(y0[m].y)};
#pragma unroll
                for (int ks = 0; ks < 2; ++ks) { const bf16x8 ag = __builtin_bit_cast(bf16x8, gt[m][ks]); const bf16x8 aw = __builtin_bit_cast(bf16x8, wy[m][ks]);
                    ns = MF16(ag, bh[ks], ns); ns = MF16(ag, bl[ks], ns); y = MF16(aw, bh[ks], y); y = MF16(aw, bl[ks], y); }
                bf16_t* yp = ((bf16_t*)(F.wsb + WS_AA)) + (tokb + 16 * m + 4 * g) * 512 + h * 64 + 16 * ni + c;
#pragma unroll
                for (int r = 0; r < 4; ++r) yp[(size_t)r * 512] = f2bf(y[r]);
                S[m] = ns;
            }
        }
    }
    asm volatile("s_waitcnt vmcnt(0)" ::: "memory");
    __syncthreads();
    if (F.tid == 0) { __builtin_amdgcn_fence(__ATOMIC_RELEASE, "agent"); asm volatile("s_waitcnt vmcnt(0)" ::: "memory"); (void)__hip_atomic_fetch_add(F.ctl + CW_SCAN_DONE, 1u, RLX_AGENT); }
}

__device__ __forceinline__ void rwkv_post(Frame& F0) {
    PHASE_FRAME(F, F0);
    const int lane = F.lane, c0 = lane * 8;
    bf16_t* OAB = ((bf16_t*)(F.wsb + WS_XN));
    LAS int* slot = (LAS int*)(F.lds + LDS_BYTES - 256) + 8;
    __syncthreads();
    if (F.tid == 0) {
        unsigned sp = 0u;
        while (__hip_atomic_load(F.ctl + CW_SCAN_DONE, __ATOMIC_RELAXED, __HIP_MEMORY_SCOPE_AGENT) < 32u) { __builtin_amdgcn_s_sleep(8); if (++sp > (1u << 24)) break; }
        __builtin_amdgcn_fence(__ATOMIC_ACQUIRE, "agent");
        slot[0] = (int)__hip_atomic_fetch_add(F.ctl + CW_Q_POST, 1u, RLX_AGENT);
    }
    __syncthreads();
    int par = 0;
    for (;;) {
        const int item = __builtin_amdgcn_readfirstlane(slot[par]);
        if (item >= 512) break;
        int nxt = 0; if (F.tid == 0) nxt = (int)__hip_atomic_fetch_add(F.ctl + CW_Q_POST, 1u, RLX_AGENT);
    for (int k2 = 0; k2 < 2; ++k2) { const int it = item * 16 + k2 * 8 + F.wave;
        const int t0 = it * 4;
        float muv[8], lw_[8], lb_[8];
#pragma unroll
        for (int e = 0; e < 8; ++e) { muv[e] = F.A.in[(I_MUV) + F.z][c0 + e]; lw_[e] = F.A.in[(I_LNXW) + F.z][c0 + e]; lb_[e] = F.A.in[(I_LNXB) + F.z][c0 + e]; }
#pragma unroll
        for (int q = 0; q < 4; ++q) { const int t = t0 + q; const bool hp = (t & (SEQ - 1)) != 0; const size_t zr = (size_t)t * ZP, zq = (size_t)(t - 1) * ZP;
            const u32x4 yw = *(const u32x4*)(((bf16_t*)(F.wsb + WS_AA)) + (size_t)t * 512 + c0);
            const u32x4 gw4 = *(const u32x4*)(OAB + (size_t)t * 1024 + 512 + c0);
            const u32x4 vz = *(const u32x4*)(((bf16_t*)(F.wsb + WS_ZA)) + zr + C_V + c0);
            u32x4 vp = (u32x4){0u, 0u, 0u, 0u}; if (hp) vp = *(const u32x4*)(((bf16_t*)(F.wsb + WS_ZA)) + zq + C_V + c0);
            const float bs = ((float*)(F.wsb + WS_BON))[(size_t)t * 8 + (lane >> 3)];
            float y[8], vs[8]; float sy = 0.f;
#pragma unroll
            for (int e = 0; e < 8; ++e) {
#define UNP(W) ((e & 1) ? bfhi(W[e >> 1]) : bflo(W[e >> 1]))
                y[e] = UNP(yw); sy += y[e]; const float v0 = UNP(vz), v1 = UNP(vp);
#undef UNP
                vs[e] = v0 + (v1 - v0) * muv[e]; }
            sy += __shfl_xor(sy, 1); sy += __shfl_xor(sy, 2); sy += __shfl_xor(sy, 4);
            const float mean = sy * (1.f / 64.f); float sv = 0.f;
#pragma unroll
            for (int e = 0; e < 8; ++e) { const float d = y[e] - mean; sv += d * d; }
            sv += __shfl_xor(sv, 1); sv += __shfl_xor(sv, 2); sv += __shfl_xor(sv, 4);
            const float rstd = __builtin_amdgcn_rsqf(sv * (1.f / 64.f) + 64e-5f); float o[8];
#pragma unroll
            for (int e = 0; e < 8; ++e) { const unsigned gwv = gw4[e >> 1]; o[e] = (((y[e] - mean) * rstd) * lw_[e] + lb_[e] + bs * vs[e]) * ((e & 1) ? bfhi(gwv) : bflo(gwv)); }
            *(u32x4*)(OAB + (size_t)t * 1024 + 512 + c0) = (u32x4){cvtpk(o[0], o[1]), cvtpk(o[2], o[3]), cvtpk(o[4], o[5]), cvtpk(o[6], o[7])};
        }
    }
        if (F.tid == 0) slot[par ^ 1] = nxt;
        __syncthreads();
        par ^= 1;
    }
}

struct AttnSt { float m, l; f32x4 o[4]; };
__device__ __forceinline__ void attn_init(AttnSt& s) { s.m = -1e30f; s.l = 0.f;
#pragma unroll
    for (int d = 0; d < 4; ++d) s.o[d] = (f32x4){0.f, 0.f, 0.f, 0.f}; }
__device__ __forceinline__ void qk_block(f32x4 (&s)[4], const bf16x8 q0, const bf16x8 q1, const bf16_t* Kb, int kp, int c, int g) {
#pragma unroll
    for (int kt = 0; kt < 4; ++kt) { const bf16_t* kr = Kb + (size_t)(16 * kt + c) * kp + 8 * g;
        const bf16x8 k0 = *(const bf16x8*)kr, k1 = *(const bf16x8*)(kr + 32);
        f32x4 z = (f32x4){0.f, 0.f, 0.f, 0.f};
        z = __builtin_amdgcn_mfma_f32_16x16x32_bf16(k0, q0, z, 0, 0, 0); s[kt] = __builtin_amdgcn_mfma_f32_16x16x32_bf16(k1, q1, z, 0, 0, 0); }
}
__device__ __forceinline__ void pv_block(f32x4 (&o)[4], const f32x4 (&p)[4], const bf16_t* VTb, int vtp, int c, int g) {
#pragma unroll
    for (int ks = 0; ks < 2; ++ks) {
        u32x4 pw; pw.x = cvtpk(p[2 * ks][0], p[2 * ks][1]); pw.y = cvtpk(p[2 * ks][2], p[2 * ks][3]); pw.z = cvtpk(p[2 * ks + 1][0], p[2 * ks + 1][1]); pw.w = cvtpk(p[2 * ks + 1][2], p[2 * ks + 1][3]);
        const bf16x8 pb = __builtin_bit_cast(bf16x8, pw);
#pragma unroll
        for (int dt = 0; dt < 4; ++dt) { const bf16_t* vr = VTb + (size_t)(16 * dt + c) * vtp + 32 * ks + 4 * g;
            const u32x2 va = *(const u32x2*)vr, vb = *(const u32x2*)(vr + 16);
            const bf16x8 a = __builtin_bit_cast(bf16x8, (u32x4){va.x, va.y, vb.x, vb.y});
            o[dt] = __builtin_amdgcn_mfma_f32_16x16x32_bf16(a, pb, o[dt], 0, 0, 0); }
    }
}
template <class Valid>
__device__ __forceinline__ void attn_block(AttnSt& st, const bf16x8 q0, const bf16x8 q1, const bf16_t* Kb, int kp, const bf16_t* VTb, int vtp, int c, int g, const Valid& valid) {
    f32x4 s[4]; qk_block(s, q0, q1, Kb, kp, c, g);
    float mx = -1e30f;
#pragma unroll
    for (int kt = 0; kt < 4; ++kt)
#pragma unroll
        for (int r = 0; r < 4; ++r) { const bool v = valid(16 * kt + 4 * g + r); s[kt][r] = v ? s[kt][r] : -1e30f; mx = fmaxf(mx, s[kt][r]); }
    mx = fmaxf(mx, __shfl_xor(mx, 16)); mx = fmaxf(mx, __shfl_xor(mx, 32));
    const float mn = fmaxf(st.m, mx), alpha = fast_exp2(st.m - mn); float ps = 0.f;
#pragma unroll
    for (int kt = 0; kt < 4; ++kt)
#pragma unroll
        for (int r = 0; r < 4; ++r) { const float p = (s[kt][r] > -1e29f) ? fast_exp2(s[kt][r] - mn) : 0.f; s[kt][r] = p; ps += p; }
    st.l = st.l * alpha + ps; st.m = mn;
#pragma unroll
    for (int d = 0; d < 4; ++d) st.o[d] = st.o[d] * alpha;
    pv_block(st.o, s, VTb, vtp, c, g);
}

constexpr int NSLOT = 8192, NK_OFF = 0, NV_OFF = 2 * NSLOT, NI_OFF = 4 * NSLOT, NACC_OFF = NI_OFF + 65536, NQ_OFF = LDS_BYTES - 256;

__device__ __forceinline__ void qk_block_lds(f32x4 (&s)[4], const bf16x8 q0, const bf16x8 q1, LAS unsigned char* Kb, int c, int g) {
#pragma unroll
    for (int kt = 0; kt < 4; ++kt) {
        const bf16x8 k0 = *(const LAS bf16x8*)(Kb + nsa_off(16 * kt + c, g)), k1 = *(const LAS bf16x8*)(Kb + nsa_off(16 * kt + c, 4 + g));
        f32x4 z = (f32x4){0.f, 0.f, 0.f, 0.f};
        z = __builtin_amdgcn_mfma_f32_16x16x32_bf16(k0, q0, z, 0, 0, 0); s[kt] = __builtin_amdgcn_mfma_f32_16x16x32_bf16(k1, q1, z, 0, 0, 0); }
}
__device__ __forceinline__ void pv_block_lds(f32x4 (&o)[4], const f32x4 (&p)[4], LAS unsigned char* Vb, int c, int g) {
#pragma unroll
    for (int ks = 0; ks < 2; ++ks) {
        u32x4 pw; pw.x = cvtpk(p[2 * ks][0], p[2 * ks][1]); pw.y = cvtpk(p[2 * ks][2], p[2 * ks][3]); pw.z = cvtpk(p[2 * ks + 1][0], p[2 * ks + 1][1]); pw.w = cvtpk(p[2 * ks + 1][2], p[2 * ks + 1][3]);
        const bf16x8 pb = __builtin_bit_cast(bf16x8, pw);
#pragma unroll
        for (int dt = 0; dt < 4; ++dt) { const bf16x8 a = *(const LAS bf16x8*)(Vb + nsa_off(16 * dt + c, 4 * ks + g));
            o[dt] = __builtin_amdgcn_mfma_f32_16x16x32_bf16(a, pb, o[dt], 0, 0, 0); }
    }
}
__device__ __forceinline__ int fbits(float x) { return __builtin_bit_cast(int, x); }
template <bool SAFE, bool MASKED, bool PV, class VA_, class VB_>
__device__ __forceinline__ void attn_block2g(AttnSt& sA, AttnSt& sB, const bf16x8 qa0, const bf16x8 qa1, const bf16x8 qb0, const bf16x8 qb1, LAS unsigned char* Kb, LAS unsigned char* Vb, int c, int g,
                                             bool needA, bool needB, bool doA, bool doB, const VA_& validA, const VB_& validB) {
    f32x4 sa[4], sb[4]; const float nma = needA ? (SAFE ? -sA.m : 0.f) : -1e30f, nmb = needB ? (SAFE ? -sB.m : 0.f) : -1e30f; const f32x4 cia = (f32x4){nma, nma, nma, nma}, cib = (f32x4){nmb, nmb, nmb, nmb};
#pragma unroll
    for (int kt = 0; kt < 4; ++kt) {
        const bf16x8 k0 = *(const LAS bf16x8*)(Kb + nsa_off(16 * kt + c, g)), k1 = *(const LAS bf16x8*)(Kb + nsa_off(16 * kt + c, 4 + g));
        sa[kt] = __builtin_amdgcn_mfma_f32_16x16x32_bf16(k0, qa0, cia, 0, 0, 0); sb[kt] = __builtin_amdgcn_mfma_f32_16x16x32_bf16(k0, qb0, cib, 0, 0, 0);
        sa[kt] = __builtin_amdgcn_mfma_f32_16x16x32_bf16(k1, qa1, sa[kt], 0, 0, 0); sb[kt] = __builtin_amdgcn_mfma_f32_16x16x32_bf16(k1, qb1, sb[kt], 0, 0, 0); }
    if (MASKED) {
#pragma unroll
        for (int kt = 0; kt < 4; ++kt)
#pragma unroll
            for (int r = 0; r < 4; ++r) { sa[kt][r] = validA(16 * kt + 4 * g + r) ? sa[kt][r] : -1e30f; sb[kt][r] = validB(16 * kt + 4 * g + r) ? sb[kt][r] : -1e30f; }
    }
if (SAFE) {
#define IB_(x) fbits(x)
    int ima = max(max(IB_(sa[0][0]), IB_(sa[0][1])), max(IB_(sa[0][2]), IB_(sa[0][3]))), imb = max(max(IB_(sb[0][0]), IB_(sb[0][1])), max(IB_(sb[0][2]), IB_(sb[0][3])));
#pragma unroll
    for (int kt = 1; kt < 4; ++kt) { ima = max(ima, max(max(IB_(sa[kt][0]), IB_(sa[kt][1])), max(IB_(sa[kt][2]), IB_(sa[kt][3])))); imb = max(imb, max(max(IB_(sb[kt][0]), IB_(sb[kt][1])), max(IB_(sb[kt][2]), IB_(sb[kt][3])))); }
#undef IB_
    if (__builtin_expect(__ballot((ima > 0x41000000) || (imb > 0x41000000)) != 0ull, 0)) {
        float mxa = (ima > 0x41000000) ? __builtin_bit_cast(float, ima) : 0.f, mxb = (imb > 0x41000000) ? __builtin_bit_cast(float, imb) : 0.f;
        mxa = fmaxf(mxa, __shfl_xor(mxa, 16)); mxa = fmaxf(mxa, __shfl_xor(mxa, 32)); mxb = fmaxf(mxb, __shfl_xor(mxb, 16)); mxb = fmaxf(mxb, __shfl_xor(mxb, 32));
        const float da = (mxa > 8.0f) ? mxa : 0.f, db = (mxb > 8.0f) ? mxb : 0.f; const float ala = fast_exp2(-da), alb = fast_exp2(-db);
        sA.m += da; sA.l *= ala; sB.m += db; sB.l *= alb;
#pragma unroll
        for (int kt = 0; kt < 4; ++kt) { sa[kt] = sa[kt] - da; sb[kt] = sb[kt] - db; }
        if (PV) {
#pragma unroll
            for (int dd = 0; dd < 4; ++dd) { sA.o[dd] = sA.o[dd] * ala; sB.o[dd] = sB.o[dd] * alb; } }
    }
    }
    float psa = 0.f, psb = 0.f;
#pragma unroll
    for (int kt = 0; kt < 4; ++kt)
#pragma unroll
        for (int r = 0; r < 4; ++r) { sa[kt][r] = fast_exp2(sa[kt][r]); psa += sa[kt][r]; sb[kt][r] = fast_exp2(sb[kt][r]); psb += sb[kt][r]; }
    sA.l += psa; sB.l += psb;
    if (PV) {
#pragma unroll
        for (int ks = 0; ks < 2; ++ks) {
            u32x4 pa, pb2; pa.x = cvtpk(sa[2 * ks][0], sa[2 * ks][1]); pa.y = cvtpk(sa[2 * ks][2], sa[2 * ks][3]); pa.z = cvtpk(sa[2 * ks + 1][0], sa[2 * ks + 1][1]); pa.w = cvtpk(sa[2 * ks + 1][2], sa[2 * ks + 1][3]);
            pb2.x = cvtpk(sb[2 * ks][0], sb[2 * ks][1]); pb2.y = cvtpk(sb[2 * ks][2], sb[2 * ks][3]); pb2.z = cvtpk(sb[2 * ks + 1][0], sb[2 * ks + 1][1]); pb2.w = cvtpk(sb[2 * ks + 1][2], sb[2 * ks + 1][3]);
            const bf16x8 fa = __builtin_bit_cast(bf16x8, pa), fb = __builtin_bit_cast(bf16x8, pb2);
#pragma unroll
            for (int dt = 0; dt < 4; ++dt) { const bf16x8 a = *(const LAS bf16x8*)(Vb + nsa_off(16 * dt + c, 4 * ks + g));
                sA.o[dt] = __builtin_amdgcn_mfma_f32_16x16x32_bf16(a, fa, sA.o[dt], 0, 0, 0);
                sB.o[dt] = __builtin_amdgcn_mfma_f32_16x16x32_bf16(a, fb, sB.o[dt], 0, 0, 0); }
        }
    }
}
#define NSA_BLOCK_LOOP(F, Kg_, kp_, Vg_, vp_, hasV_, lo_, hi_, ...) do { \
    const int kb_lo_ = (lo_), kb_hi_ = (hi_); const bool hasV__ = (hasV_); \
    if (kb_hi_ >= kb_lo_) { \
    LAS unsigned char* L_ = F.lds; const int row_ = F.tid >> 3, ch_ = F.tid & 7; const int koff_ = nsa_off(row_, ch_); \
    const size_t kpp_ = (kp_), vpp_ = (vp_); const size_t vbs_ = (vpp_ == 64) ? 4096 : 64;        \
    const GAS bf16_t* kpt_ = (const GAS bf16_t*)(Kg_) + ((size_t)64 * kb_lo_ + row_) * kpp_ + 8 * ch_; const GAS bf16_t* vpt_ = (const GAS bf16_t*)(Vg_) + (size_t)row_ * vpp_ + vbs_ * kb_lo_ + 8 * ch_; const size_t kst_ = 64 * kpp_; \
    u32x4 k0r_, v0r_ = (u32x4){0u, 0u, 0u, 0u}, k1r_ = (u32x4){0u, 0u, 0u, 0u}, v1r_ = (u32x4){0u, 0u, 0u, 0u}; \
    NSA_BL_LOAD(k0r_, v0r_, kb_lo_); if (kb_lo_ + 1 <= kb_hi_) NSA_BL_LOAD(k1r_, v1r_, kb_lo_ + 1); \
    NSA_BL_WRITE(k0r_, v0r_, 0); \
    LDS_BAR(); \
    for (int kb_ = kb_lo_; kb_ <= kb_hi_; kb_ += 2) { \
        if (kb_ + 2 <= kb_hi_) NSA_BL_LOAD(k0r_, v0r_, kb_ + 2); \
        { const int kb = kb_; LAS unsigned char* Kb = L_ + NK_OFF; LAS unsigned char* Vb = L_ + NV_OFF; __VA_ARGS__ } \
        if (kb_ + 1 <= kb_hi_) NSA_BL_WRITE(k1r_, v1r_, 1); \
        LDS_BAR(); \
        if (kb_ + 1 > kb_hi_) break; \
        if (kb_ + 3 <= kb_hi_) NSA_BL_LOAD(k1r_, v1r_, kb_ + 3); \
        { const int kb = kb_ + 1; LAS unsigned char* Kb = L_ + NK_OFF + NSLOT; LAS unsigned char* Vb = L_ + NV_OFF + NSLOT; __VA_ARGS__ } \
        if (kb_ + 2 <= kb_hi_) NSA_BL_WRITE(k0r_, v0r_, 0); \
        LDS_BAR(); \
    } } } while (0)
#define NSA_BL_LOAD(KR, VR, KB) do { KR = *(const GAS u32x4*)(kpt_ + (size_t)((KB) - kb_lo_) * kst_); if (hasV__) VR = *(const GAS u32x4*)(vpt_ + vbs_ * (size_t)((KB) - kb_lo_)); } while (0)
#define NSA_BL_WRITE(KR, VR, BS) do { *(LAS u32x4*)(L_ + NK_OFF + (BS) * NSLOT + koff_) = KR; if (hasV__) *(LAS u32x4*)(L_ + NV_OFF + (BS) * NSLOT + koff_) = VR; } while (0)
__device__ __forceinline__ void nsa_topk(LAS float* IA, LAS float* IB, int cur, int lane, int qi, unsigned& mk0, unsigned& mk1, unsigned& mk2, unsigned& mk3) {
    const int tqi = lane >> 4, sub = lane & 15; unsigned key[8];
#pragma unroll
    for (int e = 0; e < 8; ++e) { const int j = sub * 8 + e; const float v = IA[tqi * 128 + j] + ((j >= 1) ? IB[tqi * 128 + j - 1] : 0.f);
        const bool ok = (j >= 1) && (j <= cur - 1); key[e] = ok ? ((__builtin_bit_cast(unsigned, v) & ~127u) | (unsigned)(127 - j)) : 0u; }
    unsigned s0 = 0u, s1 = 0u, s2 = 0u, s3 = 0u;
    for (int rnd = 0; rnd < 14; ++rnd) {
        unsigned lm = key[0];
#pragma unroll
        for (int e = 1; e < 8; ++e) lm = lm > key[e] ? lm : key[e];
        unsigned gm = lm;
#pragma unroll
        for (int o = 1; o < 16; o <<= 1) { const unsigned x = (unsigned)__shfl_xor((int)gm, o); gm = gm > x ? gm : x; }
#pragma unroll
        for (int e = 0; e < 8; ++e) key[e] = (key[e] == gm) ? 0u : key[e];
        const int js = 127 - (int)(gm & 127u); const unsigned bit = 1u << (js & 31);
        if (gm != 0u) { if (js < 32) s0 |= bit; else if (js < 64) s1 |= bit; else if (js < 96) s2 |= bit; else s3 |= bit; }
    }
    s0 |= 1u; { const unsigned bit = 1u << (cur & 31); if (cur < 32) s0 |= bit; else if (cur < 64) s1 |= bit; else if (cur < 96) s2 |= bit; else s3 |= bit; }
    const int src = 16 * qi;
    mk0 = (unsigned)__shfl((int)s0, src); mk1 = (unsigned)__shfl((int)s1, src); mk2 = (unsigned)__shfl((int)s2, src); mk3 = (unsigned)__shfl((int)s3, src);
}
template <bool SAFE>
__device__ __forceinline__ bool nsa_item_wg(Frame& F1, int item) {
    Frame F = F1; asm volatile("" : "+v"(F.tid), "+v"(F.lane));
    const int lane = F.lane, w = F.wave, c = lane & 15, g = lane >> 4, qi = c >> 2, hh = c & 3;
    const int bg = item & 7, b = bg >> 1, g2 = bg & 1, t0w = (127 - (item >> 3)) * 64, t0 = t0w + 8 * w, tqa = t0 + qi, tqb = t0 + 4 + qi, cur = t0w >> 6;
    const size_t toka = (size_t)b * SEQ + tqa, tokb = toka + 4;
    LAS float* wscr = (LAS float*)(F.lds + NI_OFF + w * 8192); LAS float* IA = wscr; LAS float* IB = wscr + 1024;
    const bf16_t* ZAp = (bf16_t*)(F.wsb + WS_ZA);
    AttnSt sa, sb; bool bad = false;
    const bf16_t* nga = ZAp + toka * ZP + C_NG + g2 * 4 + hh; const bf16_t* ngb = ZAp + tokb * ZP + C_NG + g2 * 4 + hh;
    bf16_t* opa = ((bf16_t*)(F.wsb + WS_XN)) + toka * 1024 + (4 * g2 + hh) * 64 + 4 * g; bf16_t* opb = opa + 4 * 1024;
    LAS unsigned char* accp = F.lds + NACC_OFF + w * 4096 + lane * 8;
#define NSA_FLUSH(MODE, GA, GB) do { _Pragma("unroll") for (int dt = 0; dt < 4; ++dt) { f32x4 o1 = sa.o[dt] * (GA), o2 = sb.o[dt] * (GB); \
        if ((MODE) != 0) { const u32x2 p1 = *(const LAS u32x2*)(accp + (2 * dt) * 512), p2 = *(const LAS u32x2*)(accp + (2 * dt + 1) * 512); o1 = o1 + (f32x4){bflo(p1.x), bfhi(p1.x), bflo(p1.y), bfhi(p1.y)}; o2 = o2 + (f32x4){bflo(p2.x), bfhi(p2.x), bflo(p2.y), bfhi(p2.y)}; } \
        u32x2 w1; w1.x = cvtpk(o1[0], o1[1]); w1.y = cvtpk(o1[2], o1[3]); u32x2 w2; w2.x = cvtpk(o2[0], o2[1]); w2.y = cvtpk(o2[2], o2[3]); \
        if ((MODE) == 2) { *(u32x2*)(opa + 16 * dt) = w1; *(u32x2*)(opb + 16 * dt) = w2; } else { *(LAS u32x2*)(accp + (2 * dt) * 512) = w1; *(LAS u32x2*)(accp + (2 * dt + 1) * 512) = w2; } } } while (0)
    {
        attn_init(sa); sa.m = 0.f; attn_init(sb); sb.m = 0.f;
_Pragma("unroll")
        for (int e = 0; e < 32; ++e) wscr[e * 64 + lane] = 0.f;
        const bf16_t* qpa = ZAp + toka * ZP + (4 * g2 + hh) * 64 + 8 * g; const bf16_t* qpb = ZAp + tokb * ZP + (4 * g2 + hh) * 64 + 8 * g;
        const bf16x8 qa0 = *(const bf16x8*)qpa, qa1 = *(const bf16x8*)(qpa + 32), qb0 = *(const bf16x8*)qpb, qb1 = *(const bf16x8*)(qpb + 32);
        const int nmaxa = (tqa >= 31) ? ((tqa - 31) >> 4) : -1, nmaxb = (tqb >= 31) ? ((tqb - 31) >> 4) : -1, nkb = (((t0w + 32) >> 4) >> 6) + 1;
        const int nmin = (t0 >= 31) ? ((t0 - 31) >> 4) : -1;
        const bf16_t* KCb = ((bf16_t*)(F.wsb + WS_KC)) + (size_t)bg * 512 * 64; const bf16_t* VCTb = ((bf16_t*)(F.wsb + WS_VCT)) + (size_t)bg * 64 * 512;
        NSA_BLOCK_LOOP(F, KCb, 64, VCTb, 512, false, 0, nkb - 1, {
            if (64 * kb + 63 <= nmin) attn_block2g<SAFE, false, false>(sa, sb, qa0, qa1, qb0, qb1, Kb, Vb, c, g, true, true, true, true, [=](int off) { return true; }, [=](int off) { return true; });
            else attn_block2g<SAFE, true, false>(sa, sb, qa0, qa1, qb0, qb1, Kb, Vb, c, g, true, true, true, true, [=](int off) { return (64 * kb + off) <= nmaxa; }, [=](int off) { return (64 * kb + off) <= nmaxb; }); });
        float l1a = sa.l; l1a += __shfl_xor(l1a, 16); l1a += __shfl_xor(l1a, 32); float l1b = sb.l; l1b += __shfl_xor(l1b, 16); l1b += __shfl_xor(l1b, 32);
        if (!SAFE) bad = bad || !(l1a < 1e30f) || !(l1b < 1e30f);
        const float ila = (l1a > 0.f) ? 1.0f / l1a : 0.f, ilb = (l1b > 0.f) ? 1.0f / l1b : 0.f; const float m1a = sa.m, m1b = sb.m;
        NSA_BLOCK_LOOP(F, KCb, 64, VCTb, 512, true, 0, nkb - 1, {
            f32x4 pa[4], pb[4];
_Pragma("unroll")
            for (int kt = 0; kt < 4; ++kt) { const bf16x8 k0 = *(const LAS bf16x8*)(Kb + nsa_off(16 * kt + c, g)), k1 = *(const LAS bf16x8*)(Kb + nsa_off(16 * kt + c, 4 + g)); const f32x4 z = (f32x4){0.f, 0.f, 0.f, 0.f};
                pa[kt] = __builtin_amdgcn_mfma_f32_16x16x32_bf16(k0, qa0, z, 0, 0, 0); pb[kt] = __builtin_amdgcn_mfma_f32_16x16x32_bf16(k0, qb0, z, 0, 0, 0);
                pa[kt] = __builtin_amdgcn_mfma_f32_16x16x32_bf16(k1, qa1, pa[kt], 0, 0, 0); pb[kt] = __builtin_amdgcn_mfma_f32_16x16x32_bf16(k1, qb1, pb[kt], 0, 0, 0); }
_Pragma("unroll")
            for (int kt = 0; kt < 4; ++kt) {
_Pragma("unroll")
                for (int r = 0; r < 4; ++r) { const int n = 64 * kb + 16 * kt + 4 * g + r; pa[kt][r] = (n <= nmaxa) ? fast_exp2(pa[kt][r] - m1a) * ila : 0.f; pb[kt][r] = (n <= nmaxb) ? fast_exp2(pb[kt][r] - m1b) * ilb : 0.f; }
                float s4a = (pa[kt][0] + pa[kt][1]) + (pa[kt][2] + pa[kt][3]), p3a = pa[kt][3], s4b = (pb[kt][0] + pb[kt][1]) + (pb[kt][2] + pb[kt][3]), p3b = pb[kt][3];
                s4a += __shfl_xor(s4a, 1); s4a += __shfl_xor(s4a, 2); p3a += __shfl_xor(p3a, 1); p3a += __shfl_xor(p3a, 2);
                s4b += __shfl_xor(s4b, 1); s4b += __shfl_xor(s4b, 2); p3b += __shfl_xor(p3b, 1); p3b += __shfl_xor(p3b, 2);
                if (hh == 0) { const int j = 16 * kb + 4 * kt + g; IA[qi * 128 + j] = s4a; IB[qi * 128 + j] = p3a; IA[(4 + qi) * 128 + j] = s4b; IB[(4 + qi) * 128 + j] = p3b; } }
            pv_block_lds(sa.o, pa, Vb, c, g); pv_block_lds(sb.o, pb, Vb, c, g); });
        const float gca = sigmoidf_(bf2f(nga[0])), gcb = sigmoidf_(bf2f(ngb[0]));
        NSA_FLUSH(0, gca, gcb);
    }
    LDS_WAIT(); asm volatile("" ::: "memory");
    unsigned ma0 = 0u, ma1 = 0u, ma2 = 0u, ma3 = 0u, mb0 = 0u, mb1 = 0u, mb2 = 0u, mb3 = 0u;
    if (cur <= 15) { ma0 = (1u << (cur + 1)) - 1u; mb0 = ma0; }
    else { nsa_topk(IA, IB, cur, lane, qi, ma0, ma1, ma2, ma3); nsa_topk(IA + 512, IB + 512, cur, lane, qi, mb0, mb1, mb2, mb3); }
    const bf16_t* qpa = ((bf16_t*)(F.wsb + WS_QR)) + toka * 512 + (4 * g2 + hh) * 64 + 8 * g; const bf16_t* qpb = qpa + 4 * 512;
    const bf16x8 qa0 = *(const bf16x8*)qpa, qa1 = *(const bf16x8*)(qpa + 32), qb0 = *(const bf16x8*)qpb, qb1 = *(const bf16x8*)(qpb + 32);
    {
        attn_init(sa); sa.m = 0.f; attn_init(sb); sb.m = 0.f;
        NSA_BLOCK_LOOP(F, ((bf16_t*)(F.wsb + WS_KSB)) + (size_t)bg * SEQ * 64, 64, ((bf16_t*)(F.wsb + WS_VST)) + (size_t)bg * 64 * SEQ, 64, true, 0, cur, {
            const unsigned wa = kb < 32 ? ma0 : kb < 64 ? ma1 : kb < 96 ? ma2 : ma3, wb = kb < 32 ? mb0 : kb < 64 ? mb1 : kb < 96 ? mb2 : mb3;
            const bool needA = (wa >> (kb & 31)) & 1u, needB = (wb >> (kb & 31)) & 1u; const bool doA = __ballot(needA) != 0ull, doB = __ballot(needB) != 0ull;
            if (doA || doB) { const int lima = tqa - 64 * kb, limb = tqb - 64 * kb;
                if (kb < cur) attn_block2g<SAFE, false, true>(sa, sb, qa0, qa1, qb0, qb1, Kb, Vb, c, g, needA, needB, doA, doB, [=](int off) { return true; }, [=](int off) { return true; });
                else attn_block2g<SAFE, true, true>(sa, sb, qa0, qa1, qb0, qb1, Kb, Vb, c, g, needA, needB, doA, doB, [=](int off) { return off <= lima; }, [=](int off) { return off <= limb; }); } });
        float la = sa.l; la += __shfl_xor(la, 16); la += __shfl_xor(la, 32); float lb = sb.l; lb += __shfl_xor(lb, 16); lb += __shfl_xor(lb, 32);
        if (!SAFE) bad = bad || !(la < 1e30f) || !(lb < 1e30f);
        const float gsa = (la > 0.f) ? sigmoidf_(bf2f(nga[8])) / la : 0.f, gsb = (lb > 0.f) ? sigmoidf_(bf2f(ngb[8])) / lb : 0.f;
        NSA_FLUSH(1, gsa, gsb);
    }
    {
        attn_init(sa); sa.m = 0.f; attn_init(sb); sb.m = 0.f;
        NSA_BLOCK_LOOP(F, ((bf16_t*)(F.wsb + WS_KWB)) + (size_t)bg * SEQ * 64, 64, ((bf16_t*)(F.wsb + WS_VWT)) + (size_t)bg * 64 * SEQ, 64, true, (cur >= 8) ? cur - 8 : 0, cur, {
            const int lima = tqa - 64 * kb, limb = tqb - 64 * kb, lim0 = t0 - 64 * kb;
            if (lim0 + 7 >= 0 && lim0 - 512 < 63) {
                if (lim0 >= 63 && lim0 + 7 - 512 < 0) attn_block2g<SAFE, false, true>(sa, sb, qa0, qa1, qb0, qb1, Kb, Vb, c, g, true, true, true, true, [=](int off) { return true; }, [=](int off) { return true; });
                else attn_block2g<SAFE, true, true>(sa, sb, qa0, qa1, qb0, qb1, Kb, Vb, c, g, true, true, true, true, [=](int off) { return (off <= lima) && (off > lima - 512); }, [=](int off) { return (off <= limb) && (off > limb - 512); }); } });
        float la = sa.l; la += __shfl_xor(la, 16); la += __shfl_xor(la, 32); float lb = sb.l; lb += __shfl_xor(lb, 16); lb += __shfl_xor(lb, 32);
        if (!SAFE) bad = bad || !(la < 1e30f) || !(lb < 1e30f);
        const float gwa = (la > 0.f) ? sigmoidf_(bf2f(nga[16])) / la : 0.f, gwb = (lb > 0.f) ? sigmoidf_(bf2f(ngb[16])) / lb : 0.f;
        NSA_FLUSH(2, gwa, gwb);
    }
    return __ballot(bad) != 0ull;
}
#undef NSA_FLUSH
__device__ __forceinline__ void nsa_phase(Frame& F0) {
    PHASE_FRAME(F, F0);
    LAS int* slot = (LAS int*)(F.lds + NQ_OFF); const int myq = (int)(xb_xcc_id() & 7u);
    __syncthreads();
    for (int qq = 0; qq < 8; ++qq) {
        const int q = (myq + qq) & 7; unsigned* head = F.ctl + CW_Q_NSA + 64 * q;
        for (;;) {
            if (F.tid == 0) { *slot = (int)__hip_atomic_fetch_add(head, 1u, RLX_AGENT); slot[1] = 0; }
            __syncthreads();
            const int idx = __builtin_amdgcn_readfirstlane(*slot);
            __syncthreads();
            if (idx >= 128) break;
            const bool bad = nsa_item_wg<false>(F, (idx << 3) | q);
            if (bad && F.lane == 0) slot[1] = 1;
            __syncthreads();
            const int redo = __builtin_amdgcn_readfirstlane(slot[1]);
            __syncthreads();
            if (redo) nsa_item_wg<true>(F, (idx << 3) | q);
        }
    }
}

__device__ __forceinline__ void row_pass1(Frame& F0, const bf16_t* MIX, bf16_t* H2, bf16_t* X1B) {
    PHASE_FRAME(F, F0);
    const int lane = F.lane; f32x4 g1[4], g2[4];
#pragma unroll
    for (int j = 0; j < 4; ++j) { g1[j] = ((const f32x4*)F.A.in[(I_N1POST) + F.z])[lane + 64 * j]; g2[j] = ((const f32x4*)F.A.in[(I_N2PRE) + F.z])[lane + 64 * j]; }
    for (int m = F.gw; m < NTOK; m += F.NGW) {
        const u32x2* mr = (const u32x2*)(MIX + (size_t)m * DM) + lane; const f32x4* xr = (const f32x4*)(F.A.in[(I_X) + F.z] + (size_t)m * DM) + lane; f32x4 v[4], x[4]; float s = 0.f;
#pragma unroll
        for (int j = 0; j < 4; ++j) { const u32x2 mw = mr[64 * j]; v[j] = (f32x4){bflo(mw.x), bfhi(mw.x), bflo(mw.y), bfhi(mw.y)}; x[j] = xr[64 * j]; s += (v[j].x * v[j].x + v[j].y * v[j].y) + (v[j].z * v[j].z + v[j].w * v[j].w); }
        const float rs = 1.0f / sqrtf(wave_sum(s) * (1.f / DM) + 1e-6f); float s2 = 0.f;
        u32x2* orow = (u32x2*)(X1B + (size_t)m * DM) + lane;
#pragma unroll
        for (int j = 0; j < 4; ++j) { x[j] = x[j] + v[j] * rs * g1[j]; { u32x2 w1; w1.x = cvtpk(x[j].x, x[j].y); w1.y = cvtpk(x[j].z, x[j].w); orow[64 * j] = w1; } s2 += (x[j].x * x[j].x + x[j].y * x[j].y) + (x[j].z * x[j].z + x[j].w * x[j].w); }
        const float rs2 = 1.0f / sqrtf(wave_sum(s2) * (1.f / DM) + 1e-6f);
        u32x2* o8 = (u32x2*)(H2 + (size_t)m * DM) + lane;
#pragma unroll
        for (int j = 0; j < 4; ++j) { u32x2 w; w.x = cvtpk(x[j].x * rs2 * g2[j].x, x[j].y * rs2 * g2[j].y); w.y = cvtpk(x[j].z * rs2 * g2[j].z, x[j].w * rs2 * g2[j].w); o8[64 * j] = w; }
    }
}
__device__ __forceinline__ void row_pass2(Frame& F0, const bf16_t* Fm, const bf16_t* X1B) {
    PHASE_FRAME(F, F0);
    const int lane = F.lane; f32x4 g1[4];
#pragma unroll
    for (int j = 0; j < 4; ++j) g1[j] = ((const f32x4*)F.A.in[(I_N2POST) + F.z])[lane + 64 * j];
    for (int m = F.gw; m < NTOK; m += F.NGW) {
        const u32x2* mr = (const u32x2*)(Fm + (size_t)m * DM) + lane; f32x4* orow = (f32x4*)(F.A.out + (size_t)m * DM) + lane; const u32x2* xr = (const u32x2*)(X1B + (size_t)m * DM) + lane; f32x4 v[4], x[4]; float s = 0.f;
#pragma unroll
        for (int j = 0; j < 4; ++j) { const u32x2 mw = mr[64 * j]; v[j] = (f32x4){bflo(mw.x), bfhi(mw.x), bflo(mw.y), bfhi(mw.y)}; const u32x2 xw = xr[64 * j]; x[j] = (f32x4){bflo(xw.x), bfhi(xw.x), bflo(xw.y), bfhi(xw.y)}; s += (v[j].x * v[j].x + v[j].y * v[j].y) + (v[j].z * v[j].z + v[j].w * v[j].w); }
        const float rs = 1.0f / sqrtf(wave_sum(s) * (1.f / DM) + 1e-6f);
#pragma unroll
        for (int j = 0; j < 4; ++j) orow[64 * j] = x[j] + v[j] * rs * g1[j];
    }
}

__global__ void __launch_bounds__(NWAVES * 64, 2) hybrid_fwd(Args args) {
    extern __shared__ __attribute__((aligned(16))) unsigned char lds[];
    Frame F{args};
    F.lds = (LAS unsigned char*)lds; F.MISC = (volatile LAS unsigned*)(F.lds + MISC_OFF);
    F.tid = threadIdx.x; F.lane = F.tid & 63; F.wave = __builtin_amdgcn_readfirstlane(F.tid >> 6);
    F.G = gridDim.x; { const int bx = blockIdx.x; F.vcu = (F.G % 8 == 0) ? (bx % 8) * (F.G / 8) + bx / 8 : bx; }
    F.gw = F.vcu * NWAVES + F.wave; F.NGW = F.G * NWAVES;
    unsigned char* ws = args.ws; F.ctl = (unsigned*)(ws + WS_CTL); F.z = 0; F.wsb = (GAS unsigned char*)ws;
    for (int u = F.tid; u < (LDS_BYTES - LDSCTL_OFF) / 4; u += NWAVES * 64) ((LAS unsigned*)(F.lds + LDSCTL_OFF))[u] = 0u;
    __syncthreads();
    XcdBarrier bar = xcd_barrier_post(F.ctl + CW_BAR, F.MISC + 8);
#define GRID_BAR() xcd_barrier(bar)
    const int G = F.G, bx = (int)blockIdx.x;

    p0_prologue(F); GRID_BAR();
    { pg8::Gemm g{1024, 1024, 128u, -1}; pg8::StaticOrder S; S.init(((bf16_t*)(F.wsb + WS_XN)), ((bf16_t*)(F.wsb + WS_WIN)), NTOK, 5120, 1024, 1024, G, bx);
      EpiZ E{((bf16_t*)(F.wsb + WS_ZA)), ((bf16_t*)(F.wsb + WS_MG)), ((bf16_t*)(F.wsb + WS_QR)), ((bf16_t*)(F.wsb + WS_VST)), ((bf16_t*)(F.wsb + WS_VWT)), ((bf16_t*)(F.wsb + WS_KSB)), ((bf16_t*)(F.wsb + WS_KWB)), ((float*)(F.wsb + WS_ROPE))};
      pg8::gemm_phase(F.lds, g, S, E); GRID_BAR(); }
    { pg8::Gemm g{2048, 16 * ZP, (unsigned)(ZP * 2), -1}; CmpOrder S{F.vcu, ((bf16_t*)(F.wsb + WS_ZA)), ((bf16_t*)(F.wsb + WS_W1K)), ((bf16_t*)(F.wsb + WS_W1V))}; EpiCmp E{((bf16_t*)(F.wsb + WS_HID)), ((float*)(F.wsb + WS_B1P))};
      pg8::gemm_phase(F.lds, g, S, E);
      if (F.vcu < 32) { VM_WAIT(); __syncthreads(); cmp_stage2(F, F.vcu); } }
    rwkv_chunk_phase(F, (unsigned char*)args.out);
    GRID_BAR();
    if ((F.vcu & 31) >= 28) rwkv_scan_serial(F, (const unsigned char*)args.out, (F.vcu >> 5) * 4 + (F.vcu & 3));
    nsa_phase(F);
    rwkv_post(F);
    GRID_BAR();
    bf16_t* MIXP = (bf16_t*)(ws + WS_ZA + 128 * MiB); bf16_t* MIX = (bf16_t*)(ws + WS_ZA + 64 * MiB); bf16_t* ACT = (bf16_t*)(ws + WS_ZA); bf16_t* FM = (bf16_t*)(ws + WS_MG); bf16_t* H2 = ((bf16_t*)(F.wsb + WS_XN));
    { pg8::Gemm g{512, 1024, 128u, -1}; pg8::TwoPartOrder S; S.S.init(((bf16_t*)(F.wsb + WS_XN)), ((bf16_t*)(F.wsb + WS_WA)), NTOK, 1024, 512, 1024, G, bx); S.a2off = 1024; S.b2off = (size_t)1024 * 512 * 2; EpiMerge E{((bf16_t*)(F.wsb + WS_MG)), MIXP};
      pg8::gemm_phase(F.lds, g, S, E); GRID_BAR(); }
    { pg8::Gemm g{1024, 1024, 128u, -1}; pg8::StaticOrder S; S.init(MIXP, ((bf16_t*)(F.wsb + WS_WOUT)), NTOK, 1024, 1024, 1024, G, bx); EpiBf16Plain E{MIX, 1024};
      pg8::gemm_phase(F.lds, g, S, E); GRID_BAR(); }
    bf16_t* X1B = (bf16_t*)(ws + WS_MG + 64 * MiB);
    row_pass1(F, MIX, H2, X1B); GRID_BAR();
    { pg8::Gemm g{1024, 1024, 128u, -1}; pg8::StaticOrder S; S.init(H2, ((bf16_t*)(F.wsb + WS_WGU)), NTOK, 2 * DFF, 1024, 1024, G, bx); EpiSwiGLU E{ACT};
      pg8::gemm_phase(F.lds, g, S, E); GRID_BAR(); }
    { pg8::Gemm g{DFF, DFF, 128u, -1}; pg8::StaticOrder S; S.init(ACT, ((bf16_t*)(F.wsb + WS_WD)), NTOK, 1024, DFF, DFF, G, bx); EpiBf16Plain E{FM, 1024};
      pg8::gemm_phase(F.lds, g, S, E); GRID_BAR(); }
    row_pass2(F, FM, X1B);
}

extern "C" void kernel_launch(void* const* d_in, const int* in_sizes, int n_in, void* d_out, int out_size, void* d_ws, size_t ws_size, hipStream_t stream) {
    static int grid = 0;
    if (grid == 0) {
        if (n_in != 36 || out_size != NTOK * DM || ws_size < WS_END) { fprintf(stderr, "kernel_launch: unexpected shapes (n_in %d out %d ws %zu)\n", n_in, out_size, ws_size); grid = -1; return; }
        int dev = 0, cus = 0;
        if (hipGetDevice(&dev) != hipSuccess || hipDeviceGetAttribute(&cus, hipDeviceAttributeMultiprocessorCount, dev) != hipSuccess) { grid = -1; return; }
        if (hipFuncSetAttribute((const void*)hybrid_fwd, hipFuncAttributeMaxDynamicSharedMemorySize, LDS_BYTES) != hipSuccess) { fprintf(stderr, "kernel_launch: hipFuncSetAttribute failed\n"); grid = -1; return; }
        int per_cu = 0; (void)hipOccupancyMaxActiveBlocksPerMultiprocessor(&per_cu, (const void*)hybrid_fwd, NWAVES * 64, LDS_BYTES); (void)hipGetLastError();
        grid = cus;
        if (grid != 256) fprintf(stderr, "kernel_launch: grid %d (expected 256)\n", grid);
    }
    if (grid < 0) return;
    (void)hipMemsetAsync((char*)d_ws + WS_CTL, 0, CTL_ZERO_BYTES, stream);
    Args a{};
    for (int i = 0; i < 36; ++i) a.in[i] = (const float*)d_in[i];
    a.out = (float*)d_out; a.ws = (unsigned char*)d_ws;
    hipLaunchKernelGGL(hybrid_fwd, dim3(grid), dim3(NWAVES * 64), LDS_BYTES, stream, a);
}
```

Before: 1.912 ms.

## Defer weight transposes, split bias reduction, and rework NSA selection loops

Moves most weight transposes (branch, out, FFN weights) out of the prologue into a work-queue phase after the RWKV chunk phase, so they fill idle time before a grid barrier. It also splits the compressed-MLP bias reduction into four partial sums added in the epilogue, and pairs rows in the first RMSNorm pass. The NSA attention gains 32-bit offset addressing, a single-group block path for selected blocks where only one head group needs work, peeled and paired block loops, a fused dual top-k, and normalisation folded into the flush. The many independent edits make correctness regressions and register-pressure changes plausible.

```diff
diff --git a/kernel.hip b/kernel.hip
--- a/kernel.hip
+++ b/kernel.hip
@@ -198,7 +198,7 @@
     __device__ __forceinline__ void operator()(const AccT& acc, const pg8::Unit& u, int wr, int wc, int fr, int fq) const {
         const int kv = u.pm >> 4, rt = u.pm & 15; const int row0 = rt * 256 + wr * 64 + fr;
 #pragma unroll
-        for (int bj = 0; bj < 2; ++bj) { const int c = bj * 128 + wc * 32 + 8 * fq; const f32x4 ba = *(const f32x4*)(b1p + kv * 256 + c), bb = *(const f32x4*)(b1p + kv * 256 + c + 4);
+        for (int bj = 0; bj < 2; ++bj) { const int c = bj * 128 + wc * 32 + 8 * fq; const float* bq = b1p + kv * 256 + c; const f32x4 ba = (*(const f32x4*)bq + *(const f32x4*)(bq + 512)) + (*(const f32x4*)(bq + 1024) + *(const f32x4*)(bq + 1536)), bb = (*(const f32x4*)(bq + 4) + *(const f32x4*)(bq + 516)) + (*(const f32x4*)(bq + 1028) + *(const f32x4*)(bq + 1540));
 #pragma unroll
             for (int ai = 0; ai < 2; ++ai)
 #pragma unroll
@@ -314,6 +314,7 @@
 constexpr size_t WS_AA = 478 * MiB;
 constexpr size_t WS_END = 512 * MiB;
 constexpr int CW_BAR = 1024;
+constexpr int CW_Q_TR = 896;
 constexpr int CW_Q_POST = 768, CW_SCAN_DONE = 832;
 constexpr int CW_Q_CHUNK = 5120, CW_Q_NSA = 128;
 
@@ -440,52 +441,67 @@
     LDS_WAIT(); asm volatile("" ::: "memory");
 }
 
+constexpr int TR_IN = 16 * 160, TR_A = 8 * 32, TR_O = 16 * 32, TR_GU = 16 * 176, TR_D = 44 * 32, TR_1 = 32 * 8;
+constexpr int TR_DEF0 = TR_IN, TR_DEF1 = TR_IN + 2 * TR_A + TR_O + TR_GU + TR_D, TR_ALL = TR_DEF1 + 2 * TR_1;
+__device__ __forceinline__ void tr_item(Frame& F, int it, LAS float* scr, int lane) {
+    constexpr int I_IN = TR_IN, I_A = TR_A, I_O = TR_O, I_GU = TR_GU, I_D = TR_D, I_1 = TR_1;
+    int r = it;
+        if (r < I_IN) { const float* W = F.A.in[(I_WIN) + F.z]; transpose_item([&](int n) -> const float* { const int s = zcol_src(n); return s < 0 ? nullptr : W + s; }, 5048, ((bf16_t*)(F.wsb + WS_WIN)), 1024, scr, r / 160, r % 160, lane); return; } r -= I_IN;
+        if (r < I_A) { const float* W = F.A.in[(I_WBA) + F.z]; transpose_item([&](int n) -> const float* { return W + n; }, 1024, ((bf16_t*)(F.wsb + WS_WA)), 512, scr, r / 32, r % 32, lane); return; } r -= I_A;
+        if (r < I_A) { const float* W = F.A.in[(I_WBB) + F.z]; transpose_item([&](int n) -> const float* { return W + n; }, 1024, ((bf16_t*)(F.wsb + WS_WB)), 512, scr, r / 32, r % 32, lane); return; } r -= I_A;
+        if (r < I_O) { const float* W = F.A.in[(I_WOUT) + F.z]; transpose_item([&](int n) -> const float* { return W + n; }, 1024, ((bf16_t*)(F.wsb + WS_WOUT)), 1024, scr, r / 32, r % 32, lane); return; } r -= I_O;
+        if (r < I_GU) { const float* Wg = F.A.in[(I_WGATE) + F.z]; const float* Wu = F.A.in[(I_WUP) + F.z];
+            transpose_item([&](int n) -> const float* { const int tl = n >> 8, w = n & 255; return (w < 128) ? Wg + tl * 128 + w : Wu + tl * 128 + (w - 128); }, DFF, ((bf16_t*)(F.wsb + WS_WGU)), 1024, scr, r / 176, r % 176, lane); return; } r -= I_GU;
+        if (r < I_D) { const float* W = F.A.in[(I_WDOWN) + F.z]; transpose_item([&](int n) -> const float* { return W + n; }, 1024, ((bf16_t*)(F.wsb + WS_WD)), DFF, scr, r / 32, r % 32, lane); return; } r -= I_D;
+        if (r < I_1) { const float* W = F.A.in[(I_W1K) + F.z]; transpose_item([&](int n) -> const float* { return W + n; }, 256, ((bf16_t*)(F.wsb + WS_W1K)), 2048, scr, r / 8, r % 8, lane); return; } r -= I_1;
+        { const float* W = F.A.in[(I_W1V) + F.z]; transpose_item([&](int n) -> const float* { return W + n; }, 256, ((bf16_t*)(F.wsb + WS_W1V)), 2048, scr, r / 8, r % 8, lane); }
+}
+__device__ __forceinline__ void deferred_transposes(Frame& F0) {
+    PHASE_FRAME(F, F0);
+    LAS float* scr = (LAS float*)(F.lds + F.wave * 16384); LAS int* slot = (LAS int*)(F.lds + LDS_BYTES - 256) + 16;
+    constexpr int NG = (TR_DEF1 - TR_DEF0 + 7) / 8;
+    __syncthreads();
+    for (;;) {
+        if (F.tid == 0) *slot = (int)__hip_atomic_fetch_add(F.ctl + CW_Q_TR, 1u, RLX_AGENT);
+        __syncthreads();
+        const int gi = __builtin_amdgcn_readfirstlane(*slot);
+        __syncthreads();
+        if (gi >= NG) break;
+        const int it = TR_DEF0 + gi * 8 + F.wave;
+        if (it < TR_DEF1) tr_item(F, it, scr, F.lane);
+    }
+}
+
 __device__ __forceinline__ void p0_prologue(Frame& F0) {
     PHASE_FRAME(F, F0);
     LAS float* scr = (LAS float*)(F.lds + F.wave * 16384);
     const int gw = F.gw, NGW = F.NGW, lane = F.lane;
-    constexpr int I_IN = 16 * 160, I_A = 8 * 32, I_O = 16 * 32, I_GU = 16 * 176, I_D = 44 * 32, I_1 = 32 * 8;
-    constexpr int NITEMS = I_IN + 2 * I_A + I_O + I_GU + I_D + 2 * I_1;
-    for (int it = gw; it < NITEMS; it += NGW) {
-        int r = it;
-        if (r < I_IN) { const float* W = F.A.in[(I_WIN) + F.z]; transpose_item([&](int n) -> const float* { const int s = zcol_src(n); return s < 0 ? nullptr : W + s; }, 5048, ((bf16_t*)(F.wsb + WS_WIN)), 1024, scr, r / 160, r % 160, lane); continue; } r -= I_IN;
-        if (r < I_A) { const float* W = F.A.in[(I_WBA) + F.z]; transpose_item([&](int n) -> const float* { return W + n; }, 1024, ((bf16_t*)(F.wsb + WS_WA)), 512, scr, r / 32, r % 32, lane); continue; } r -= I_A;
-        if (r < I_A) { const float* W = F.A.in[(I_WBB) + F.z]; transpose_item([&](int n) -> const float* { return W + n; }, 1024, ((bf16_t*)(F.wsb + WS_WB)), 512, scr, r / 32, r % 32, lane); continue; } r -= I_A;
-        if (r < I_O) { const float* W = F.A.in[(I_WOUT) + F.z]; transpose_item([&](int n) -> const float* { return W + n; }, 1024, ((bf16_t*)(F.wsb + WS_WOUT)), 1024, scr, r / 32, r % 32, lane); continue; } r -= I_O;
-        if (r < I_GU) { const float* Wg = F.A.in[(I_WGATE) + F.z]; const float* Wu = F.A.in[(I_WUP) + F.z];
-            transpose_item([&](int n) -> const float* { const int tl = n >> 8, w = n & 255; return (w < 128) ? Wg + tl * 128 + w : Wu + tl * 128 + (w - 128); }, DFF, ((bf16_t*)(F.wsb + WS_WGU)), 1024, scr, r / 176, r % 176, lane); continue; } r -= I_GU;
-        if (r < I_D) { const float* W = F.A.in[(I_WDOWN) + F.z]; transpose_item([&](int n) -> const float* { return W + n; }, 1024, ((bf16_t*)(F.wsb + WS_WD)), DFF, scr, r / 32, r % 32, lane); continue; } r -= I_D;
-        if (r < I_1) { const float* W = F.A.in[(I_W1K) + F.z]; transpose_item([&](int n) -> const float* { return W + n; }, 256, ((bf16_t*)(F.wsb + WS_W1K)), 2048, scr, r / 8, r % 8, lane); continue; } r -= I_1;
-        { const float* W = F.A.in[(I_W1V) + F.z]; transpose_item([&](int n) -> const float* { return W + n; }, 256, ((bf16_t*)(F.wsb + WS_W1V)), 2048, scr, r / 8, r % 8, lane); }
-    }
+    for (int it = gw; it < TR_IN + 2 * TR_1; it += NGW) tr_item(F, (it < TR_IN) ? it : it + (TR_DEF1 - TR_DEF0), scr, lane);
     { const float* gp = F.A.in[(I_N1PRE) + F.z];
       f32x4 gv[4];
 #pragma unroll
       for (int j = 0; j < 4; ++j) gv[j] = ((const f32x4*)gp)[lane + 64 * j];
-      for (int m = gw; m < NTOK; m += 4 * NGW) {
-        f32x4 v[4][4]; float ss[4];
-#pragma unroll
-        for (int q = 0; q < 4; ++q) { const f32x4* xr = (const f32x4*)(F.A.in[(I_X) + F.z] + (size_t)(m + q * NGW) * DM) + lane;
-#pragma unroll
-            for (int j = 0; j < 4; ++j) v[q][j] = xr[64 * j]; }
-#pragma unroll
-        for (int q = 0; q < 4; ++q) { float s = 0.f;
-#pragma unroll
-            for (int j = 0; j < 4; ++j) s += (v[q][j].x * v[q][j].x + v[q][j].y * v[q][j].y) + (v[q][j].z * v[q][j].z + v[q][j].w * v[q][j].w);
-            ss[q] = __builtin_amdgcn_rsqf(wave_sum(s) * (1.f / DM) + 1e-6f); }
-#pragma unroll
-        for (int q = 0; q < 4; ++q) { u32x2* o8 = (u32x2*)(((bf16_t*)(F.wsb + WS_XN)) + (size_t)(m + q * NGW) * DM) + lane; const float rs = ss[q];
-#pragma unroll
-            for (int j = 0; j < 4; ++j) { u32x2 w; w.x = cvtpk(v[q][j].x * rs * gv[j].x, v[q][j].y * rs * gv[j].y); w.y = cvtpk(v[q][j].z * rs * gv[j].z, v[q][j].w * rs * gv[j].w); o8[64 * j] = w; } } } }
+      for (int m = gw; m < NTOK; m += 2 * NGW) {
+        const int m2 = m + NGW;
+        const f32x4* xr = (const f32x4*)(F.A.in[(I_X) + F.z] + (size_t)m * DM) + lane; const f32x4* xr2 = (const f32x4*)(F.A.in[(I_X) + F.z] + (size_t)m2 * DM) + lane; f32x4 v[4], w4[4]; float s = 0.f, s2 = 0.f;
+#pragma unroll
+        for (int j = 0; j < 4; ++j) { v[j] = xr[64 * j]; w4[j] = xr2[64 * j]; }
+#pragma unroll
+        for (int j = 0; j < 4; ++j) { s += (v[j].x * v[j].x + v[j].y * v[j].y) + (v[j].z * v[j].z + v[j].w * v[j].w); s2 += (w4[j].x * w4[j].x + w4[j].y * w4[j].y) + (w4[j].z * w4[j].z + w4[j].w * w4[j].w); }
+        const float rs = 1.0f / sqrtf(wave_sum(s) * (1.f / DM) + 1e-6f), rs2 = 1.0f / sqrtf(wave_sum(s2) * (1.f / DM) + 1e-6f);
+        u32x2* o8 = (u32x2*)(((bf16_t*)(F.wsb + WS_XN)) + (size_t)m * DM) + lane; u32x2* o82 = (u32x2*)(((bf16_t*)(F.wsb + WS_XN)) + (size_t)m2 * DM) + lane;
+#pragma unroll
+        for (int j = 0; j < 4; ++j) { u32x2 w; w.x = cvtpk(v[j].x * rs * gv[j].x, v[j].y * rs * gv[j].y); w.y = cvtpk(v[j].z * rs * gv[j].z, v[j].w * rs * gv[j].w); o8[64 * j] = w;
+            u32x2 w2; w2.x = cvtpk(w4[j].x * rs2 * gv[j].x, w4[j].y * rs2 * gv[j].y); w2.y = cvtpk(w4[j].z * rs2 * gv[j].z, w4[j].w * rs2 * gv[j].w); o82[64 * j] = w2; } } }
     { const int gt = gw * 64 + lane, NT = NGW * 64;
       for (int i = gt; i < SEQ * 32; i += NT) { const int t = i >> 5, f = i & 31; const float inv = 1.0f / powf(10000.0f, (float)(2 * f) / 64.0f); const float ang = (float)t * inv; float sn, cs; sincosf(ang, &sn, &cs); ((float*)(F.wsb + WS_ROPE))[2 * i] = cs; ((float*)(F.wsb + WS_ROPE))[2 * i + 1] = sn; } }
     { const int gt = gw * 64 + lane, NT = NGW * 64;
       for (int i = gt; i < 512 * 32; i += NT) { const int cch = i >> 5, r = i & 31; ((bf16_t*)(F.wsb + WS_W2W))[i] = f2bf(F.A.in[(I_WW2) + F.z][(size_t)r * 512 + cch]); ((bf16_t*)(F.wsb + WS_W2A))[i] = f2bf(F.A.in[(I_WA2) + F.z][(size_t)r * 512 + cch]); }
       for (int i = gt; i < 512 * 96; i += NT) { const int cch = i / 96, r = i % 96; ((bf16_t*)(F.wsb + WS_WGT))[i] = f2bf(F.A.in[(I_WG2) + F.z][(size_t)r * 512 + cch]); } }
-    for (int o = gw; o < 512; o += NGW) { const int kv = o >> 8, j = o & 255; const float* pe = F.A.in[(kv ? I_PEV : I_PEK) + F.z]; const float* w1 = F.A.in[(kv ? I_W1V : I_W1K) + F.z]; float s = 0.f;
-#pragma unroll
-        for (int i = 0; i < 32; ++i) { const int k = lane + 64 * i; s += pe[k] * w1[(size_t)k * 256 + j]; }
-        s = wave_sum(s); if (lane == 0) ((float*)(F.wsb + WS_B1P))[o] = s + F.A.in[(kv ? I_B1V : I_B1K) + F.z][j]; }
+    for (int u = gw; u < 2048; u += NGW) { const int o = u & 511, qtr = u >> 9, kv = o >> 8, j = o & 255; const float* pe = F.A.in[(kv ? I_PEV : I_PEK) + F.z]; const float* w1 = F.A.in[(kv ? I_W1V : I_W1K) + F.z]; float s = 0.f;
+#pragma unroll
+        for (int i = 0; i < 8; ++i) { const int k = 512 * qtr + lane + 64 * i; s += pe[k] * w1[(size_t)k * 256 + j]; }
+        s = wave_sum(s); if (lane == 0) ((float*)(F.wsb + WS_B1P))[qtr * 512 + o] = s + ((qtr == 0) ? F.A.in[(kv ? I_B1V : I_B1K) + F.z][j] : 0.f); }
 }
 
 __device__ __forceinline__ void cmp_stage2(Frame& F0, int unit) {
@@ -579,7 +595,7 @@
     __syncthreads();
     if (F.tid == 0) qslot2[0] = (int)__hip_atomic_fetch_add(qhead, 1u, RLX_AGENT);
     __syncthreads();
-    int blk = qslot2[0]; int nticket = 0;
+    int blk = __builtin_amdgcn_readfirstlane(qslot2[0]); int nticket = 0;
     for (int it_ = 0;; ++it_) {
         if (blk >= 512) break;
         int h = hq; asm volatile("" : "+s"(h));
@@ -738,7 +754,7 @@
             if (F.tid == 0) qslot2[(it_ + 1) & 1] = nticket;
             LDS_BAR();
         }
-        blk = qslot2[(it_ + 1) & 1];
+        blk = __builtin_amdgcn_readfirstlane(qslot2[(it_ + 1) & 1]);
     }
 #undef CHUNK_LOAD
 }
@@ -980,8 +996,8 @@
     const int kb_lo_ = (lo_), kb_hi_ = (hi_); const bool hasV__ = (hasV_); \
     if (kb_hi_ >= kb_lo_) { \
     LAS unsigned char* L_ = F.lds; const int row_ = F.tid >> 3, ch_ = F.tid & 7; const int koff_ = nsa_off(row_, ch_); \
-    const size_t kpp_ = (kp_), vpp_ = (vp_); const size_t vbs_ = (vpp_ == 64) ? 4096 : 64;        \
-    const GAS bf16_t* kpt_ = (const GAS bf16_t*)(Kg_) + ((size_t)64 * kb_lo_ + row_) * kpp_ + 8 * ch_; const GAS bf16_t* vpt_ = (const GAS bf16_t*)(Vg_) + (size_t)row_ * vpp_ + vbs_ * kb_lo_ + 8 * ch_; const size_t kst_ = 64 * kpp_; \
+    const unsigned kpp_ = (kp_), vpp_ = (vp_); const unsigned vbs_ = ((vpp_ == 64u) ? 4096u : 64u) * 2u;        \
+    const unsigned kpt_ = (unsigned)(Kg_) + ((64u * kb_lo_ + row_) * kpp_ + 8u * ch_) * 2u, vpt_ = (unsigned)(Vg_) + (row_ * vpp_ + 8u * ch_) * 2u + vbs_ * kb_lo_; const unsigned kst_ = 64u * kpp_ * 2u;        \
     u32x4 k0r_, v0r_ = (u32x4){0u, 0u, 0u, 0u}, k1r_ = (u32x4){0u, 0u, 0u, 0u}, v1r_ = (u32x4){0u, 0u, 0u, 0u}; \
     NSA_BL_LOAD(k0r_, v0r_, kb_lo_); if (kb_lo_ + 1 <= kb_hi_) NSA_BL_LOAD(k1r_, v1r_, kb_lo_ + 1); \
     NSA_BL_WRITE(k0r_, v0r_, 0); \
@@ -997,55 +1013,158 @@
         if (kb_ + 2 <= kb_hi_) NSA_BL_WRITE(k0r_, v0r_, 0); \
         LDS_BAR(); \
     } } } while (0)
-#define NSA_BL_LOAD(KR, VR, KB) do { KR = *(const GAS u32x4*)(kpt_ + (size_t)((KB) - kb_lo_) * kst_); if (hasV__) VR = *(const GAS u32x4*)(vpt_ + vbs_ * (size_t)((KB) - kb_lo_)); } while (0)
+__device__ __forceinline__ void attn_block1g(AttnSt& st, const bf16x8 q0, const bf16x8 q1, LAS unsigned char* Kb, LAS unsigned char* Vb, int c, int g, bool need) {
+    f32x4 sc[4]; const float nm = need ? 0.f : -1e30f; const f32x4 ci = (f32x4){nm, nm, nm, nm};
+#pragma unroll
+    for (int kt = 0; kt < 4; ++kt) {
+        const bf16x8 k0 = *(const LAS bf16x8*)(Kb + nsa_off(16 * kt + c, g)), k1 = *(const LAS bf16x8*)(Kb + nsa_off(16 * kt + c, 4 + g));
+        sc[kt] = __builtin_amdgcn_mfma_f32_16x16x32_bf16(k0, q0, ci, 0, 0, 0); sc[kt] = __builtin_amdgcn_mfma_f32_16x16x32_bf16(k1, q1, sc[kt], 0, 0, 0); }
+    float ps = 0.f;
+#pragma unroll
+    for (int kt = 0; kt < 4; ++kt)
+#pragma unroll
+        for (int r = 0; r < 4; ++r) { sc[kt][r] = fast_exp2(sc[kt][r]); ps += sc[kt][r]; }
+    st.l += ps;
+#pragma unroll
+    for (int ks = 0; ks < 2; ++ks) {
+        u32x4 pa; pa.x = cvtpk(sc[2 * ks][0], sc[2 * ks][1]); pa.y = cvtpk(sc[2 * ks][2], sc[2 * ks][3]); pa.z = cvtpk(sc[2 * ks + 1][0], sc[2 * ks + 1][1]); pa.w = cvtpk(sc[2 * ks + 1][2], sc[2 * ks + 1][3]);
+        const bf16x8 fa = __builtin_bit_cast(bf16x8, pa);
+#pragma unroll
+        for (int dt = 0; dt < 4; ++dt) { const bf16x8 a = *(const LAS bf16x8*)(Vb + nsa_off(16 * dt + c, 4 * ks + g)); st.o[dt] = __builtin_amdgcn_mfma_f32_16x16x32_bf16(a, fa, st.o[dt], 0, 0, 0); }
+    }
+}
+#define NSA_BLOCK_LOOP_PEEL(F, Kg_, kp_, Vg_, vp_, lo_, hi_, MAIN, LAST) do { \
+    const int kb_lo_ = (lo_), kb_hi_ = (hi_); const bool hasV__ = true; \
+    if (kb_hi_ >= kb_lo_) { \
+    LAS unsigned char* L_ = F.lds; const int row_ = F.tid >> 3, ch_ = F.tid & 7; const int koff_ = nsa_off(row_, ch_); \
+    const unsigned kpp_ = (kp_), vpp_ = (vp_); const unsigned vbs_ = ((vpp_ == 64u) ? 4096u : 64u) * 2u; \
+    const unsigned kpt_ = (unsigned)(Kg_) + ((64u * kb_lo_ + row_) * kpp_ + 8u * ch_) * 2u, vpt_ = (unsigned)(Vg_) + (row_ * vpp_ + 8u * ch_) * 2u + vbs_ * kb_lo_; const unsigned kst_ = 64u * kpp_ * 2u; \
+    u32x4 k0r_, v0r_ = (u32x4){0u, 0u, 0u, 0u}, k1r_ = (u32x4){0u, 0u, 0u, 0u}, v1r_ = (u32x4){0u, 0u, 0u, 0u}; \
+    NSA_BL_LOAD(k0r_, v0r_, kb_lo_); if (kb_lo_ + 1 <= kb_hi_) NSA_BL_LOAD(k1r_, v1r_, kb_lo_ + 1); \
+    NSA_BL_WRITE(k0r_, v0r_, 0); \
+    LDS_BAR(); \
+    for (int kb_ = kb_lo_; kb_ < kb_hi_; kb_ += 2) { \
+        if (kb_ + 2 <= kb_hi_) NSA_BL_LOAD(k0r_, v0r_, kb_ + 2); \
+        { const int kb = kb_; LAS unsigned char* Kb = L_ + NK_OFF; LAS unsigned char* Vb = L_ + NV_OFF; MAIN } \
+        NSA_BL_WRITE(k1r_, v1r_, 1); \
+        LDS_BAR(); \
+        if (kb_ + 1 >= kb_hi_) break; \
+        if (kb_ + 3 <= kb_hi_) NSA_BL_LOAD(k1r_, v1r_, kb_ + 3); \
+        { const int kb = kb_ + 1; LAS unsigned char* Kb = L_ + NK_OFF + NSLOT; LAS unsigned char* Vb = L_ + NV_OFF + NSLOT; MAIN } \
+        NSA_BL_WRITE(k0r_, v0r_, 0); \
+        LDS_BAR(); \
+    } \
+    { const int kb = kb_hi_; const int par_ = (kb_hi_ - kb_lo_) & 1; LAS unsigned char* Kb = L_ + NK_OFF + par_ * NSLOT; LAS unsigned char* Vb = L_ + NV_OFF + par_ * NSLOT; LAST } \
+    LDS_BAR(); \
+    } } while (0)
+#define NSA_PL_LOAD(KR, VR, KB) do { KR = WSL(u32x4, kpt_ + (unsigned)(KB) * 8192u); VR = WSL(u32x4, vpt_ + (unsigned)(KB) * 8192u); } while (0)
+#define NSA_PL_WRITE(KR, VR, PB, H) do { *(LAS u32x4*)(L_ + NK_OFF + (PB) + (H) * NSLOT + koff_) = KR; *(LAS u32x4*)(L_ + NV_OFF + (PB) + (H) * NSLOT + koff_) = VR; } while (0)
+#define NSA_BLOCK_LOOP_PAIR(F, Kg_, Vg_, hi_, MAIN, LAST) do { \
+    const int nb_ = (hi_); \
+    LAS unsigned char* L_ = F.lds; const int row_ = F.tid >> 3, ch_ = F.tid & 7; const int koff_ = nsa_off(row_, ch_); \
+    const unsigned kpt_ = (unsigned)(Kg_) + (row_ * 64u + 8u * ch_) * 2u, vpt_ = (unsigned)(Vg_) + (row_ * 64u + 8u * ch_) * 2u; \
+    u32x4 k0r_, v0r_, k1r_ = (u32x4){0u, 0u, 0u, 0u}, v1r_ = (u32x4){0u, 0u, 0u, 0u}; \
+    NSA_PL_LOAD(k0r_, v0r_, 0); if (1 <= nb_) NSA_PL_LOAD(k1r_, v1r_, 1); \
+    NSA_PL_WRITE(k0r_, v0r_, 0u, 0); NSA_PL_WRITE(k1r_, v1r_, 0u, 1); \
+    if (2 <= nb_) NSA_PL_LOAD(k0r_, v0r_, 2); if (3 <= nb_) NSA_PL_LOAD(k1r_, v1r_, 3); \
+    LDS_BAR(); \
+    for (int p_ = 0; p_ < nb_; p_ += 2) { \
+        const unsigned pb_ = (p_ & 2) ? 4u * NSLOT : 0u; \
+        { const int kb = p_; LAS unsigned char* Kb = L_ + NK_OFF + pb_; LAS unsigned char* Vb = L_ + NV_OFF + pb_; MAIN } \
+        if (p_ + 1 >= nb_) break; \
+        { const int kb = p_ + 1; LAS unsigned char* Kb = L_ + NK_OFF + pb_ + NSLOT; LAS unsigned char* Vb = L_ + NV_OFF + pb_ + NSLOT; MAIN } \
+        NSA_PL_WRITE(k0r_, v0r_, pb_ ^ (4u * NSLOT), 0); NSA_PL_WRITE(k1r_, v1r_, pb_ ^ (4u * NSLOT), 1); \
+        if (p_ + 4 <= nb_) NSA_PL_LOAD(k0r_, v0r_, p_ + 4); if (p_ + 5 <= nb_) NSA_PL_LOAD(k1r_, v1r_, p_ + 5); \
+        LDS_BAR(); \
+    } \
+    { const int kb = nb_; const unsigned pl_ = ((nb_ & 2) ? 4u * NSLOT : 0u) + (unsigned)(nb_ & 1) * NSLOT; LAS unsigned char* Kb = L_ + NK_OFF + pl_; LAS unsigned char* Vb = L_ + NV_OFF + pl_; LAST } \
+    LDS_BAR(); \
+    } while (0)
+#define NSA_TL_WRITE(KR, VR, SB, H) do { *(LAS u32x4*)(L_ + (SB) + (H) * NSLOT + koff_) = KR; *(LAS u32x4*)(L_ + (SB) + 3 * NSLOT + (H) * NSLOT + koff_) = VR; } while (0)
+#define NSA_BLOCK_LOOP_TRI(F, Kg_, Vg_, hi_, MAIN, LAST) do { \
+    const int nb_ = (hi_); \
+    LAS unsigned char* L_ = F.lds; const int row_ = F.tid >> 3, ch_ = F.tid & 7; const int koff_ = nsa_off(row_, ch_); \
+    const unsigned kpt_ = (unsigned)(Kg_) + (row_ * 64u + 8u * ch_) * 2u, vpt_ = (unsigned)(Vg_) + (row_ * 64u + 8u * ch_) * 2u; \
+    u32x4 k0r_, v0r_, k1r_ = (u32x4){0u, 0u, 0u, 0u}, v1r_ = (u32x4){0u, 0u, 0u, 0u}, k2r_ = (u32x4){0u, 0u, 0u, 0u}, v2r_ = (u32x4){0u, 0u, 0u, 0u}; \
+    NSA_PL_LOAD(k0r_, v0r_, 0); if (1 <= nb_) NSA_PL_LOAD(k1r_, v1r_, 1); if (2 <= nb_) NSA_PL_LOAD(k2r_, v2r_, 2); \
+    LDS_BAR(); \
+    NSA_TL_WRITE(k0r_, v0r_, 0u, 0); NSA_TL_WRITE(k1r_, v1r_, 0u, 1); NSA_TL_WRITE(k2r_, v2r_, 0u, 2); \
+    if (3 <= nb_) NSA_PL_LOAD(k0r_, v0r_, 3); if (4 <= nb_) NSA_PL_LOAD(k1r_, v1r_, 4); if (5 <= nb_) NSA_PL_LOAD(k2r_, v2r_, 5); \
+    LDS_BAR(); \
+    unsigned sb_ = 0u; int p_ = 0; \
+    for (; ; p_ += 3) { \
+        if (p_ >= nb_) break; \
+        { const int kb = p_; LAS unsigned char* Kb = L_ + sb_; LAS unsigned char* Vb = L_ + sb_ + 3 * NSLOT; MAIN } \
+        if (p_ + 1 >= nb_) break; \
+        { const int kb = p_ + 1; LAS unsigned char* Kb = L_ + sb_ + NSLOT; LAS unsigned char* Vb = L_ + sb_ + 4 * NSLOT; MAIN } \
+        if (p_ + 2 >= nb_) break; \
+        { const int kb = p_ + 2; LAS unsigned char* Kb = L_ + sb_ + 2 * NSLOT; LAS unsigned char* Vb = L_ + sb_ + 5 * NSLOT; MAIN } \
+        sb_ ^= 6u * NSLOT; \
+        NSA_TL_WRITE(k0r_, v0r_, sb_, 0); NSA_TL_WRITE(k1r_, v1r_, sb_, 1); NSA_TL_WRITE(k2r_, v2r_, sb_, 2); \
+        if (p_ + 6 <= nb_) NSA_PL_LOAD(k0r_, v0r_, p_ + 6); if (p_ + 7 <= nb_) NSA_PL_LOAD(k1r_, v1r_, p_ + 7); if (p_ + 8 <= nb_) NSA_PL_LOAD(k2r_, v2r_, p_ + 8); \
+        LDS_BAR(); \
+    } \
+    { const int kb = nb_; const unsigned pl_ = sb_ + (unsigned)(nb_ - p_) * NSLOT; LAS unsigned char* Kb = L_ + pl_; LAS unsigned char* Vb = L_ + pl_ + 3 * NSLOT; LAST } \
+    LDS_BAR(); \
+    } while (0)
+#define NSA_BL_LOAD(KR, VR, KB) do { KR = WSL(u32x4, kpt_ + (unsigned)((KB) - kb_lo_) * kst_); if (hasV__) VR = WSL(u32x4, vpt_ + vbs_ * (unsigned)((KB) - kb_lo_)); } while (0)
 #define NSA_BL_WRITE(KR, VR, BS) do { *(LAS u32x4*)(L_ + NK_OFF + (BS) * NSLOT + koff_) = KR; if (hasV__) *(LAS u32x4*)(L_ + NV_OFF + (BS) * NSLOT + koff_) = VR; } while (0)
-__device__ __forceinline__ void nsa_topk(LAS float* IA, LAS float* IB, int cur, int lane, int qi, unsigned& mk0, unsigned& mk1, unsigned& mk2, unsigned& mk3) {
-    const int tqi = lane >> 4, sub = lane & 15; unsigned key[8];
-#pragma unroll
-    for (int e = 0; e < 8; ++e) { const int j = sub * 8 + e; const float v = IA[tqi * 128 + j] + ((j >= 1) ? IB[tqi * 128 + j - 1] : 0.f);
-        const bool ok = (j >= 1) && (j <= cur - 1); key[e] = ok ? ((__builtin_bit_cast(unsigned, v) & ~127u) | (unsigned)(127 - j)) : 0u; }
-    unsigned s0 = 0u, s1 = 0u, s2 = 0u, s3 = 0u;
+__device__ __forceinline__ unsigned row_max16(unsigned x) {
+#define RM_(CTRL) { const unsigned t_ = (unsigned)__builtin_amdgcn_update_dpp(0, (int)x, CTRL, 0xF, 0xF, false); x = x > t_ ? x : t_; }
+    RM_(0xB1) RM_(0x4E) RM_(0x124) RM_(0x128)
+#undef RM_
+    return x;
+}
+__device__ __forceinline__ void nsa_topk2(LAS float* IA, LAS float* IB, int cur, int lane, int qi, unsigned& ma0, unsigned& ma1, unsigned& ma2, unsigned& ma3, unsigned& mb0, unsigned& mb1, unsigned& mb2, unsigned& mb3) {
+    const int tqi = lane >> 4, sub = lane & 15; unsigned ka[8], kb2[8];
+#pragma unroll
+    for (int e = 0; e < 8; ++e) { const int j = sub * 8 + e; const bool ok = (j >= 1) && (j <= cur - 1);
+        const float va = IA[tqi * 128 + j] + ((j >= 1) ? IB[tqi * 128 + j - 1] : 0.f), vb = IA[512 + tqi * 128 + j] + ((j >= 1) ? IB[512 + tqi * 128 + j - 1] : 0.f);
+        ka[e] = ok ? ((__builtin_bit_cast(unsigned, va) & ~127u) | (unsigned)(127 - j)) : 0u; kb2[e] = ok ? ((__builtin_bit_cast(unsigned, vb) & ~127u) | (unsigned)(127 - j)) : 0u; }
+    unsigned a0 = 0u, a1 = 0u, a2 = 0u, a3 = 0u, b0 = 0u, b1 = 0u, b2 = 0u, b3 = 0u;
     for (int rnd = 0; rnd < 14; ++rnd) {
-        unsigned lm = key[0];
-#pragma unroll
-        for (int e = 1; e < 8; ++e) lm = lm > key[e] ? lm : key[e];
-        unsigned gm = lm;
-#pragma unroll
-        for (int o = 1; o < 16; o <<= 1) { const unsigned x = (unsigned)__shfl_xor((int)gm, o); gm = gm > x ? gm : x; }
-#pragma unroll
-        for (int e = 0; e < 8; ++e) key[e] = (key[e] == gm) ? 0u : key[e];
-        const int js = 127 - (int)(gm & 127u); const unsigned bit = 1u << (js & 31);
-        if (gm != 0u) { if (js < 32) s0 |= bit; else if (js < 64) s1 |= bit; else if (js < 96) s2 |= bit; else s3 |= bit; }
-    }
-    s0 |= 1u; { const unsigned bit = 1u << (cur & 31); if (cur < 32) s0 |= bit; else if (cur < 64) s1 |= bit; else if (cur < 96) s2 |= bit; else s3 |= bit; }
+        unsigned la = ka[0], lb = kb2[0];
+#pragma unroll
+        for (int e = 1; e < 8; ++e) { la = la > ka[e] ? la : ka[e]; lb = lb > kb2[e] ? lb : kb2[e]; }
+        const unsigned ga = row_max16(la), gb = row_max16(lb);
+#pragma unroll
+        for (int e = 0; e < 8; ++e) { ka[e] = (ka[e] == ga) ? 0u : ka[e]; kb2[e] = (kb2[e] == gb) ? 0u : kb2[e]; }
+        const int ja = 127 - (int)(ga & 127u), jb = 127 - (int)(gb & 127u); const unsigned ba = ga ? (1u << (ja & 31)) : 0u, bb = gb ? (1u << (jb & 31)) : 0u; const int wa = ja >> 5, wb = jb >> 5;
+        a0 |= (wa == 0) ? ba : 0u; a1 |= (wa == 1) ? ba : 0u; a2 |= (wa == 2) ? ba : 0u; a3 |= (wa == 3) ? ba : 0u;
+        b0 |= (wb == 0) ? bb : 0u; b1 |= (wb == 1) ? bb : 0u; b2 |= (wb == 2) ? bb : 0u; b3 |= (wb == 3) ? bb : 0u;
+    }
+    { const unsigned bit = 1u << (cur & 31); const int wc = cur >> 5; const unsigned c0 = ((wc == 0) ? bit : 0u) | 1u, c1 = (wc == 1) ? bit : 0u, c2 = (wc == 2) ? bit : 0u, c3 = (wc == 3) ? bit : 0u;
+      a0 |= c0; a1 |= c1; a2 |= c2; a3 |= c3; b0 |= c0; b1 |= c1; b2 |= c2; b3 |= c3; }
     const int src = 16 * qi;
-    mk0 = (unsigned)__shfl((int)s0, src); mk1 = (unsigned)__shfl((int)s1, src); mk2 = (unsigned)__shfl((int)s2, src); mk3 = (unsigned)__shfl((int)s3, src);
+    ma0 = (unsigned)__shfl((int)a0, src); ma1 = (unsigned)__shfl((int)a1, src); ma2 = (unsigned)__shfl((int)a2, src); ma3 = (unsigned)__shfl((int)a3, src);
+    mb0 = (unsigned)__shfl((int)b0, src); mb1 = (unsigned)__shfl((int)b1, src); mb2 = (unsigned)__shfl((int)b2, src); mb3 = (unsigned)__shfl((int)b3, src);
 }
 template <bool SAFE>
 __device__ __forceinline__ bool nsa_item_wg(Frame& F1, int item) {
     Frame F = F1; asm volatile("" : "+v"(F.tid), "+v"(F.lane));
     const int lane = F.lane, w = F.wave, c = lane & 15, g = lane >> 4, qi = c >> 2, hh = c & 3;
     const int bg = item & 7, b = bg >> 1, g2 = bg & 1, t0w = (127 - (item >> 3)) * 64, t0 = t0w + 8 * w, tqa = t0 + qi, tqb = t0 + 4 + qi, cur = t0w >> 6;
-    const size_t toka = (size_t)b * SEQ + tqa, tokb = toka + 4;
+    const unsigned toka = (unsigned)(b * SEQ + tqa), tokb = toka + 4u;
+#define WSL(T, OFF) (*(const GAS T*)(F.wsb + (size_t)(unsigned)(OFF)))
+#define WSS(T, OFF) (*(GAS T*)(F.wsb + (size_t)(unsigned)(OFF)))
     LAS float* wscr = (LAS float*)(F.lds + NI_OFF + w * 8192); LAS float* IA = wscr; LAS float* IB = wscr + 1024;
-    const bf16_t* ZAp = (bf16_t*)(F.wsb + WS_ZA);
     AttnSt sa, sb; bool bad = false;
-    const bf16_t* nga = ZAp + toka * ZP + C_NG + g2 * 4 + hh; const bf16_t* ngb = ZAp + tokb * ZP + C_NG + g2 * 4 + hh;
-    bf16_t* opa = ((bf16_t*)(F.wsb + WS_XN)) + toka * 1024 + (4 * g2 + hh) * 64 + 4 * g; bf16_t* opb = opa + 4 * 1024;
+    const unsigned nga = (unsigned)WS_ZA + (toka * ZP + C_NG + g2 * 4 + hh) * 2u, ngb = nga + 4u * ZP * 2u;
+    const unsigned opa = (unsigned)WS_XN + (toka * 1024u + (4 * g2 + hh) * 64 + 4 * g) * 2u, opb = opa + 4u * 1024u * 2u;
     LAS unsigned char* accp = F.lds + NACC_OFF + w * 4096 + lane * 8;
 #define NSA_FLUSH(MODE, GA, GB) do { _Pragma("unroll") for (int dt = 0; dt < 4; ++dt) { f32x4 o1 = sa.o[dt] * (GA), o2 = sb.o[dt] * (GB); \
         if ((MODE) != 0) { const u32x2 p1 = *(const LAS u32x2*)(accp + (2 * dt) * 512), p2 = *(const LAS u32x2*)(accp + (2 * dt + 1) * 512); o1 = o1 + (f32x4){bflo(p1.x), bfhi(p1.x), bflo(p1.y), bfhi(p1.y)}; o2 = o2 + (f32x4){bflo(p2.x), bfhi(p2.x), bflo(p2.y), bfhi(p2.y)}; } \
         u32x2 w1; w1.x = cvtpk(o1[0], o1[1]); w1.y = cvtpk(o1[2], o1[3]); u32x2 w2; w2.x = cvtpk(o2[0], o2[1]); w2.y = cvtpk(o2[2], o2[3]); \
-        if ((MODE) == 2) { *(u32x2*)(opa + 16 * dt) = w1; *(u32x2*)(opb + 16 * dt) = w2; } else { *(LAS u32x2*)(accp + (2 * dt) * 512) = w1; *(LAS u32x2*)(accp + (2 * dt + 1) * 512) = w2; } } } while (0)
+        if ((MODE) == 2) { WSS(u32x2, opa + 32 * dt) = w1; WSS(u32x2, opb + 32 * dt) = w2; } else { *(LAS u32x2*)(accp + (2 * dt) * 512) = w1; *(LAS u32x2*)(accp + (2 * dt + 1) * 512) = w2; } } } while (0)
     {
         attn_init(sa); sa.m = 0.f; attn_init(sb); sb.m = 0.f;
 _Pragma("unroll")
         for (int e = 0; e < 32; ++e) wscr[e * 64 + lane] = 0.f;
-        const bf16_t* qpa = ZAp + toka * ZP + (4 * g2 + hh) * 64 + 8 * g; const bf16_t* qpb = ZAp + tokb * ZP + (4 * g2 + hh) * 64 + 8 * g;
-        const bf16x8 qa0 = *(const bf16x8*)qpa, qa1 = *(const bf16x8*)(qpa + 32), qb0 = *(const bf16x8*)qpb, qb1 = *(const bf16x8*)(qpb + 32);
+        const unsigned qpa = (unsigned)WS_ZA + (toka * ZP + (4 * g2 + hh) * 64 + 8 * g) * 2u, qpb = qpa + 4u * ZP * 2u;
+        const bf16x8 qa0 = WSL(bf16x8, qpa), qa1 = WSL(bf16x8, qpa + 64), qb0 = WSL(bf16x8, qpb), qb1 = WSL(bf16x8, qpb + 64);
         const int nmaxa = (tqa >= 31) ? ((tqa - 31) >> 4) : -1, nmaxb = (tqb >= 31) ? ((tqb - 31) >> 4) : -1, nkb = (((t0w + 32) >> 4) >> 6) + 1;
         const int nmin = (t0 >= 31) ? ((t0 - 31) >> 4) : -1;
-        const bf16_t* KCb = ((bf16_t*)(F.wsb + WS_KC)) + (size_t)bg * 512 * 64; const bf16_t* VCTb = ((bf16_t*)(F.wsb + WS_VCT)) + (size_t)bg * 64 * 512;
+        const unsigned KCb = (unsigned)WS_KC + (unsigned)bg * 512u * 64u * 2u, VCTb = (unsigned)WS_VCT + (unsigned)bg * 64u * 512u * 2u;
         NSA_BLOCK_LOOP(F, KCb, 64, VCTb, 512, false, 0, nkb - 1, {
             if (64 * kb + 63 <= nmin) attn_block2g<SAFE, false, false>(sa, sb, qa0, qa1, qb0, qb1, Kb, Vb, c, g, true, true, true, true, [=](int off) { return true; }, [=](int off) { return true; });
             else attn_block2g<SAFE, true, false>(sa, sb, qa0, qa1, qb0, qb1, Kb, Vb, c, g, true, true, true, true, [=](int off) { return (64 * kb + off) <= nmaxa; }, [=](int off) { return (64 * kb + off) <= nmaxb; }); });
@@ -1061,44 +1180,49 @@
 _Pragma("unroll")
             for (int kt = 0; kt < 4; ++kt) {
 _Pragma("unroll")
-                for (int r = 0; r < 4; ++r) { const int n = 64 * kb + 16 * kt + 4 * g + r; pa[kt][r] = (n <= nmaxa) ? fast_exp2(pa[kt][r] - m1a) * ila : 0.f; pb[kt][r] = (n <= nmaxb) ? fast_exp2(pb[kt][r] - m1b) * ilb : 0.f; }
-                float s4a = (pa[kt][0] + pa[kt][1]) + (pa[kt][2] + pa[kt][3]), p3a = pa[kt][3], s4b = (pb[kt][0] + pb[kt][1]) + (pb[kt][2] + pb[kt][3]), p3b = pb[kt][3];
+                for (int r = 0; r < 4; ++r) { const int n = 64 * kb + 16 * kt + 4 * g + r; pa[kt][r] = (n <= nmaxa) ? fast_exp2(SAFE ? pa[kt][r] - m1a : pa[kt][r]) : 0.f; pb[kt][r] = (n <= nmaxb) ? fast_exp2(SAFE ? pb[kt][r] - m1b : pb[kt][r]) : 0.f; }
+                float s4a = ((pa[kt][0] + pa[kt][1]) + (pa[kt][2] + pa[kt][3])) * ila, p3a = pa[kt][3] * ila, s4b = ((pb[kt][0] + pb[kt][1]) + (pb[kt][2] + pb[kt][3])) * ilb, p3b = pb[kt][3] * ilb;
                 s4a += __shfl_xor(s4a, 1); s4a += __shfl_xor(s4a, 2); p3a += __shfl_xor(p3a, 1); p3a += __shfl_xor(p3a, 2);
                 s4b += __shfl_xor(s4b, 1); s4b += __shfl_xor(s4b, 2); p3b += __shfl_xor(p3b, 1); p3b += __shfl_xor(p3b, 2);
                 if (hh == 0) { const int j = 16 * kb + 4 * kt + g; IA[qi * 128 + j] = s4a; IB[qi * 128 + j] = p3a; IA[(4 + qi) * 128 + j] = s4b; IB[(4 + qi) * 128 + j] = p3b; } }
             pv_block_lds(sa.o, pa, Vb, c, g); pv_block_lds(sb.o, pb, Vb, c, g); });
-        const float gca = sigmoidf_(bf2f(nga[0])), gcb = sigmoidf_(bf2f(ngb[0]));
-        NSA_FLUSH(0, gca, gcb);
+        const float gca = sigmoidf_(bf2f(WSL(bf16_t, nga))), gcb = sigmoidf_(bf2f(WSL(bf16_t, ngb)));
+        NSA_FLUSH(0, gca * ila, gcb * ilb);
     }
     LDS_WAIT(); asm volatile("" ::: "memory");
     unsigned ma0 = 0u, ma1 = 0u, ma2 = 0u, ma3 = 0u, mb0 = 0u, mb1 = 0u, mb2 = 0u, mb3 = 0u;
     if (cur <= 15) { ma0 = (1u << (cur + 1)) - 1u; mb0 = ma0; }
-    else { nsa_topk(IA, IB, cur, lane, qi, ma0, ma1, ma2, ma3); nsa_topk(IA + 512, IB + 512, cur, lane, qi, mb0, mb1, mb2, mb3); }
-    const bf16_t* qpa = ((bf16_t*)(F.wsb + WS_QR)) + toka * 512 + (4 * g2 + hh) * 64 + 8 * g; const bf16_t* qpb = qpa + 4 * 512;
-    const bf16x8 qa0 = *(const bf16x8*)qpa, qa1 = *(const bf16x8*)(qpa + 32), qb0 = *(const bf16x8*)qpb, qb1 = *(const bf16x8*)(qpb + 32);
+    else nsa_topk2(IA, IB, cur, lane, qi, ma0, ma1, ma2, ma3, mb0, mb1, mb2, mb3);
+    const unsigned qpa = (unsigned)WS_QR + (toka * 512u + (4 * g2 + hh) * 64 + 8 * g) * 2u, qpb = qpa + 4u * 512u * 2u;
+    const bf16x8 qa0 = WSL(bf16x8, qpa), qa1 = WSL(bf16x8, qpa + 64), qb0 = WSL(bf16x8, qpb), qb1 = WSL(bf16x8, qpb + 64);
     {
         attn_init(sa); sa.m = 0.f; attn_init(sb); sb.m = 0.f;
-        NSA_BLOCK_LOOP(F, ((bf16_t*)(F.wsb + WS_KSB)) + (size_t)bg * SEQ * 64, 64, ((bf16_t*)(F.wsb + WS_VST)) + (size_t)bg * 64 * SEQ, 64, true, 0, cur, {
-            const unsigned wa = kb < 32 ? ma0 : kb < 64 ? ma1 : kb < 96 ? ma2 : ma3, wb = kb < 32 ? mb0 : kb < 64 ? mb1 : kb < 96 ? mb2 : mb3;
+        unsigned mwa = 0u, mwb = 0u;
+#define SEL_NEED_ if ((kb & 31) == 0) { mwa = kb < 32 ? ma0 : kb < 64 ? ma1 : kb < 96 ? ma2 : ma3; mwb = kb < 32 ? mb0 : kb < 64 ? mb1 : kb < 96 ? mb2 : mb3; } const unsigned wa = mwa, wb = mwb; \
             const bool needA = (wa >> (kb & 31)) & 1u, needB = (wb >> (kb & 31)) & 1u; const bool doA = __ballot(needA) != 0ull, doB = __ballot(needB) != 0ull;
-            if (doA || doB) { const int lima = tqa - 64 * kb, limb = tqb - 64 * kb;
-                if (kb < cur) attn_block2g<SAFE, false, true>(sa, sb, qa0, qa1, qb0, qb1, Kb, Vb, c, g, needA, needB, doA, doB, [=](int off) { return true; }, [=](int off) { return true; });
-                else attn_block2g<SAFE, true, true>(sa, sb, qa0, qa1, qb0, qb1, Kb, Vb, c, g, needA, needB, doA, doB, [=](int off) { return off <= lima; }, [=](int off) { return off <= limb; }); } });
+#define SEL_MAIN_ { SEL_NEED_ if (SAFE || (doA && doB)) { if (doA || doB) attn_block2g<SAFE, false, true>(sa, sb, qa0, qa1, qb0, qb1, Kb, Vb, c, g, needA, needB, doA, doB, [=](int off) { return true; }, [=](int off) { return true; }); } \
+            else if (doA) attn_block1g(sa, qa0, qa1, Kb, Vb, c, g, needA); else if (doB) attn_block1g(sb, qb0, qb1, Kb, Vb, c, g, needB); }
+#define SEL_LAST_ { SEL_NEED_ const int lima = tqa - 64 * kb, limb = tqb - 64 * kb; \
+            attn_block2g<SAFE, true, true>(sa, sb, qa0, qa1, qb0, qb1, Kb, Vb, c, g, needA, needB, doA, doB, [=](int off) { return off <= lima; }, [=](int off) { return off <= limb; }); }
+        NSA_BLOCK_LOOP_TRI(F, (unsigned)WS_KSB + (unsigned)bg * SEQ * 64u * 2u, (unsigned)WS_VST + (unsigned)bg * 64u * SEQ * 2u, cur, SEL_MAIN_, SEL_LAST_);
+#undef SEL_NEED_
+#undef SEL_MAIN_
+#undef SEL_LAST_
         float la = sa.l; la += __shfl_xor(la, 16); la += __shfl_xor(la, 32); float lb = sb.l; lb += __shfl_xor(lb, 16); lb += __shfl_xor(lb, 32);
         if (!SAFE) bad = bad || !(la < 1e30f) || !(lb < 1e30f);
-        const float gsa = (la > 0.f) ? sigmoidf_(bf2f(nga[8])) / la : 0.f, gsb = (lb > 0.f) ? sigmoidf_(bf2f(ngb[8])) / lb : 0.f;
+        const float gsa = (la > 0.f) ? sigmoidf_(bf2f(WSL(bf16_t, nga + 16))) / la : 0.f, gsb = (lb > 0.f) ? sigmoidf_(bf2f(WSL(bf16_t, ngb + 16))) / lb : 0.f;
         NSA_FLUSH(1, gsa, gsb);
     }
     {
         attn_init(sa); sa.m = 0.f; attn_init(sb); sb.m = 0.f;
-        NSA_BLOCK_LOOP(F, ((bf16_t*)(F.wsb + WS_KWB)) + (size_t)bg * SEQ * 64, 64, ((bf16_t*)(F.wsb + WS_VWT)) + (size_t)bg * 64 * SEQ, 64, true, (cur >= 8) ? cur - 8 : 0, cur, {
+        NSA_BLOCK_LOOP(F, (unsigned)WS_KWB + (unsigned)bg * SEQ * 64u * 2u, 64, (unsigned)WS_VWT + (unsigned)bg * 64u * SEQ * 2u, 64, true, (cur >= 8) ? cur - 8 : 0, cur, {
             const int lima = tqa - 64 * kb, limb = tqb - 64 * kb, lim0 = t0 - 64 * kb;
             if (lim0 + 7 >= 0 && lim0 - 512 < 63) {
                 if (lim0 >= 63 && lim0 + 7 - 512 < 0) attn_block2g<SAFE, false, true>(sa, sb, qa0, qa1, qb0, qb1, Kb, Vb, c, g, true, true, true, true, [=](int off) { return true; }, [=](int off) { return true; });
                 else attn_block2g<SAFE, true, true>(sa, sb, qa0, qa1, qb0, qb1, Kb, Vb, c, g, true, true, true, true, [=](int off) { return (off <= lima) && (off > lima - 512); }, [=](int off) { return (off <= limb) && (off > limb - 512); }); } });
         float la = sa.l; la += __shfl_xor(la, 16); la += __shfl_xor(la, 32); float lb = sb.l; lb += __shfl_xor(lb, 16); lb += __shfl_xor(lb, 32);
         if (!SAFE) bad = bad || !(la < 1e30f) || !(lb < 1e30f);
-        const float gwa = (la > 0.f) ? sigmoidf_(bf2f(nga[16])) / la : 0.f, gwb = (lb > 0.f) ? sigmoidf_(bf2f(ngb[16])) / lb : 0.f;
+        const float gwa = (la > 0.f) ? sigmoidf_(bf2f(WSL(bf16_t, nga + 32))) / la : 0.f, gwb = (lb > 0.f) ? sigmoidf_(bf2f(WSL(bf16_t, ngb + 32))) / lb : 0.f;
         NSA_FLUSH(2, gwa, gwb);
     }
     return __ballot(bad) != 0ull;
@@ -1182,6 +1306,7 @@
       pg8::gemm_phase(F.lds, g, S, E);
       if (F.vcu < 32) { VM_WAIT(); __syncthreads(); cmp_stage2(F, F.vcu); } }
     rwkv_chunk_phase(F, (unsigned char*)args.out);
+    deferred_transposes(F);
     GRID_BAR();
     if ((F.vcu & 31) >= 28) rwkv_scan_serial(F, (const unsigned char*)args.out, (F.vcu >> 5) * 4 + (F.vcu & 3));
     nsa_phase(F);
```

After: 1.797 ms. -6.0%, faster.
